# Kernel tuning notes

Measured on AMD Instinct MI355X. Metric: run time of the kernel, lower is better.

The kernel has to match this reference:

```python
"""Hybrid decoder block: one layer (DEPTH=1) of a parallel-branch hybrid trunk.

Inputs:
  x  (BATCH, SEQ, D_MODEL) residual stream
  c  (BATCH, D_MODEL) per-sequence conditioning vector (adaLN shift/scale/gate)
  plus all learned parameters (per-layer tensors carry a leading DEPTH axis).
Output:
  (BATCH, SEQ, D_MODEL) updated residual stream.

Per layer:
  1. mixer sub-layer: adaLN-modulated pre-RMSNorm -> ONE combined input projection whose
     columns are split among [HGRN2 q,f,i,g | SWA q,k,v | branch gates]; branch A = HGRN2
     gated linear recurrence with state expansion (chunkwise), branch B = sliding-window GQA
     (window 128) with learned sinks, QK-norm and shared T5 relative bias (banded blocks);
     each branch projected to D_MODEL, merged by per-channel sigmoid gates, then ONE output
     projection; adaLN-gated residual add.
  2. channel sub-layer: adaLN-modulated pre-RMSNorm -> squared-ReLU MLP -> adaLN-gated add.
"""
import math
import jax, jax.numpy as jnp
from jax import lax

D_MODEL = 2048
BATCH = 8
SEQ = 2048
DEPTH = 1

HG_HEADS = 8
HG_DK = 128
HG_DV = 128
HG_WIDTH = HG_HEADS * HG_DK
HG_CHUNK = 64

AT_HEADS = 16
AT_KV_HEADS = 4
AT_HEAD_DIM = 64
AT_GROUP = AT_HEADS // AT_KV_HEADS
AT_WIDTH = AT_HEADS * AT_HEAD_DIM
KV_WIDTH = AT_KV_HEADS * AT_HEAD_DIM
WINDOW = 128
BLOCK = 128

N_BUCKETS = 32
MAX_EXACT = N_BUCKETS // 2
MAX_DISTANCE = 128

D_FF = 4 * D_MODEL
N_BRANCH = 2
EPS = 1e-6
NEG_INF = -1e30

IN_WIDTH = 4 * HG_WIDTH + AT_WIDTH + 2 * KV_WIDTH + N_BRANCH * D_MODEL
IN_OFFSETS = (
    HG_WIDTH,
    2 * HG_WIDTH,
    3 * HG_WIDTH,
    4 * HG_WIDTH,
    4 * HG_WIDTH + AT_WIDTH,
    4 * HG_WIDTH + AT_WIDTH + KV_WIDTH,
    4 * HG_WIDTH + AT_WIDTH + 2 * KV_WIDTH,
    4 * HG_WIDTH + AT_WIDTH + 2 * KV_WIDTH + D_MODEL,
)


def rms_norm(x, g):
    xf = x.astype(jnp.float32)
    y = xf * lax.rsqrt(jnp.mean(xf * xf, axis=-1, keepdims=True) + EPS)
    return (y * g.astype(jnp.float32)).astype(x.dtype)


def modulate(h, shift, scale):
    return h * (1.0 + scale[:, None, :]) + shift[:, None, :]


def t5_causal_bucket(n):
    """n = query_pos - key_pos >= 0 (int32) -> bucket id in [0, N_BUCKETS)."""
    nf = jnp.maximum(n, 1).astype(jnp.float32)
    large = MAX_EXACT + (jnp.log(nf / MAX_EXACT) / math.log(MAX_DISTANCE / MAX_EXACT)
                         * (N_BUCKETS - MAX_EXACT)).astype(jnp.int32)
    large = jnp.minimum(large, N_BUCKETS - 1)
    return jnp.where(n < MAX_EXACT, n, large)


def band_geometry(n_blocks):
    """Banded layout: query block n (BLOCK rows) sees keys of blocks n-1 and n (2*BLOCK cols)."""
    i = jnp.arange(BLOCK, dtype=jnp.int32)[:, None]
    j = jnp.arange(2 * BLOCK, dtype=jnp.int32)[None, :]
    dist = i - j + BLOCK
    blk = jnp.arange(n_blocks, dtype=jnp.int32)[:, None, None]
    key_pos = blk * BLOCK - BLOCK + j
    mask = (dist >= 0) & (dist < WINDOW) & (key_pos >= 0)
    bucket = t5_causal_bucket(jnp.maximum(dist, 0))
    return mask, bucket


def hgrn2_chunkwise(q, log_f, k, v):
    """S_t = diag(f_t) S_{t-1} + k_t^T v_t (k_t = 1 - f_t), o_t = S_t^T q_t.
    q, log_f, k: (B, H, L, DK) float32; v: (B, H, L, DV) float32 -> (B, H, L, DV)."""
    B, H, L, DK = q.shape
    DV = v.shape[-1]
    C = HG_CHUNK
    N = L // C
    q = q.reshape(B, H, N, C, DK)
    k = k.reshape(B, H, N, C, DK)
    v = v.reshape(B, H, N, C, DV)
    b = jnp.cumsum(log_f.reshape(B, H, N, C, DK), axis=3)
    ref = b[:, :, :, C // 2 - 1:C // 2]
    b_last = b[:, :, :, C - 1:]
    scores = jnp.einsum('bhncd,bhnsd->bhncs', q * jnp.exp(b - ref), k * jnp.exp(ref - b))
    causal = jnp.tril(jnp.ones((C, C), dtype=bool))
    scores = jnp.where(causal, scores, 0.0)
    o = jnp.einsum('bhncs,bhnsv->bhncv', scores, v)
    upd = jnp.einsum('bhncd,bhncv->bhndv', k * jnp.exp(b_last - b), v)
    decay = jnp.exp(b_last[:, :, :, 0])

    def step(S, xs):
        dec, u = xs
        return dec[..., None] * S + u, S

    _, S_prev = lax.scan(step, jnp.zeros((B, H, DK, DV), q.dtype),
                         (jnp.moveaxis(decay, 2, 0), jnp.moveaxis(upd, 2, 0)))
    S_prev = jnp.moveaxis(S_prev, 0, 2)
    o = o + jnp.einsum('bhncd,bhndv->bhncv', q * jnp.exp(b), S_prev)
    return o.reshape(B, H, L, DV)


def sink_swa(q, k, v, sinks, rel_bias_table):
    """Sliding-window GQA with learned per-head sinks and T5 bias.
    q (B, L, AT_HEADS, D), k/v (B, L, AT_KV_HEADS, D) -> (B, L, AT_WIDTH)."""
    B, L = q.shape[0], q.shape[1]
    nb = L // BLOCK
    qb = q.reshape(B, nb, BLOCK, AT_KV_HEADS, AT_GROUP, AT_HEAD_DIM)

    def band(t):
        tb = t.reshape(B, nb, BLOCK, AT_KV_HEADS, AT_HEAD_DIM)
        prev = jnp.pad(tb, ((0, 0), (1, 0), (0, 0), (0, 0), (0, 0)))[:, :-1]
        return jnp.concatenate([prev, tb], axis=2)

    kk, vv = band(k), band(v)
    mask, bucket = band_geometry(nb)
    bias = jnp.transpose(rel_bias_table[bucket], (2, 0, 1)).astype(jnp.float32)
    bias = bias.reshape(AT_KV_HEADS, AT_GROUP, BLOCK, 2 * BLOCK)
    scale = AT_HEAD_DIM ** -0.5
    logits = jnp.einsum('bnqkgd,bnskd->bnkgqs', qb, kk).astype(jnp.float32) * scale + bias
    logits = jnp.where(mask[None, :, None, None], logits, NEG_INF)
    sink = jnp.broadcast_to(sinks.astype(jnp.float32).reshape(AT_KV_HEADS, AT_GROUP, 1, 1),
                            logits.shape[:-1] + (1,))
    p = jax.nn.softmax(jnp.concatenate([logits, sink], axis=-1), axis=-1)[..., :2 * BLOCK]
    o = jnp.einsum('bnkgqs,bnskd->bnqkgd', p.astype(vv.dtype), vv)
    return o.reshape(B, L, AT_WIDTH)


def setup_inputs(seed: int = 0) -> dict:
    key = jax.random.key(seed)
    ks = jax.random.split(key, 20)

    def nrm(k, shape, s):
        return jax.random.normal(k, shape, jnp.float32) * s

    return {
        "x": nrm(ks[0], (BATCH, SEQ, D_MODEL), 1.0),
        "c": nrm(ks[1], (BATCH, D_MODEL), 1.0),
        "w_ada": nrm(ks[2], (DEPTH, D_MODEL, 6 * D_MODEL), 0.5 * D_MODEL ** -0.5),
        "b_ada": nrm(ks[3], (DEPTH, 6 * D_MODEL), 0.02),
        "norm1_g": 1.0 + nrm(ks[4], (DEPTH, D_MODEL), 0.02),
        "norm2_g": 1.0 + nrm(ks[5], (DEPTH, D_MODEL), 0.02),
        "w_in": nrm(ks[6], (DEPTH, D_MODEL, IN_WIDTH), D_MODEL ** -0.5),
        "hg_lb_logits": nrm(ks[7], (DEPTH + 1, HG_WIDTH), 1.0),
        "hg_out_norm_g": 1.0 + nrm(ks[8], (DEPTH, HG_DV), 0.02),
        "q_norm_g": 1.0 + nrm(ks[9], (DEPTH, AT_HEAD_DIM), 0.02),
        "k_norm_g": 1.0 + nrm(ks[10], (DEPTH, AT_HEAD_DIM), 0.02),
        "attn_sinks": nrm(ks[11], (DEPTH, AT_HEADS), 1.0),
        "rel_bias_table": nrm(ks[12], (N_BUCKETS, AT_HEADS), 0.5),
        "w_branch_hg": nrm(ks[13], (DEPTH, HG_WIDTH, D_MODEL), HG_WIDTH ** -0.5),
        "w_branch_attn": nrm(ks[14], (DEPTH, AT_WIDTH, D_MODEL), AT_WIDTH ** -0.5),
        "w_out": nrm(ks[15], (DEPTH, D_MODEL, D_MODEL), D_MODEL ** -0.5),
        "w_ff1": nrm(ks[16], (DEPTH, D_MODEL, D_FF), D_MODEL ** -0.5),
        "w_ff2": nrm(ks[17], (DEPTH, D_FF, D_MODEL), D_FF ** -0.5),
    }


def reference(x, c, w_ada, b_ada, norm1_g, norm2_g, w_in, hg_lb_logits, hg_out_norm_g,
              q_norm_g, k_norm_g, attn_sinks, rel_bias_table, w_branch_hg, w_branch_attn,
              w_out, w_ff1, w_ff2):
    B, L, _ = x.shape
    lb_all = jnp.cumsum(jax.nn.softmax(hg_lb_logits.astype(jnp.float32), axis=0), axis=0)
    c_act = jax.nn.silu(c)
    for l in range(DEPTH):
        ada = c_act @ w_ada[l] + b_ada[l]
        shift1, scale1, gate1, shift2, scale2, gate2 = jnp.split(ada, 6, axis=-1)

        h = modulate(rms_norm(x, norm1_g[l]), shift1, scale1)
        proj = h @ w_in[l]
        hq, hf, hi, hg, aq, ak, av, gate_hg, gate_at = jnp.split(proj, IN_OFFSETS, axis=-1)

        lb = lb_all[l]
        f = lb + (1.0 - lb) * jax.nn.sigmoid(hf.astype(jnp.float32))
        log_f = jnp.log(f)

        def to_heads(t):
            return t.reshape(B, L, HG_HEADS, HG_DK).transpose(0, 2, 1, 3)

        o_hg = hgrn2_chunkwise(to_heads(jax.nn.silu(hq.astype(jnp.float32))), to_heads(log_f),
                               to_heads(1.0 - f), to_heads(hi.astype(jnp.float32)))
        o_hg = o_hg.transpose(0, 2, 1, 3).astype(x.dtype)
        o_hg = rms_norm(o_hg, hg_out_norm_g[l]) * jax.nn.silu(hg.reshape(B, L, HG_HEADS, HG_DV))
        o_hg = o_hg.reshape(B, L, HG_WIDTH)

        q = rms_norm(aq.reshape(B, L, AT_HEADS, AT_HEAD_DIM), q_norm_g[l])
        k = rms_norm(ak.reshape(B, L, AT_KV_HEADS, AT_HEAD_DIM), k_norm_g[l])
        v = av.reshape(B, L, AT_KV_HEADS, AT_HEAD_DIM)
        o_at = sink_swa(q, k, v, attn_sinks[l], rel_bias_table)

        merged = (jax.nn.sigmoid(gate_hg) * (o_hg @ w_branch_hg[l])
                  + jax.nn.sigmoid(gate_at) * (o_at @ w_branch_attn[l]))
        x = x + gate1[:, None, :] * (merged @ w_out[l])

        h2 = modulate(rms_norm(x, norm2_g[l]), shift2, scale2)
        ff = jnp.square(jax.nn.relu(h2 @ w_ff1[l])) @ w_ff2[l]
        x = x + gate2[:, None, :] * ff
    return x
```

## Files before the change

kernel.hip:

```cpp
#include <hip/hip_runtime.h>
#include <type_traits>
#include <cstdio>
#include <cstdint>

#ifndef GEMM_SP2
#define GEMM_SP2 true
#endif
#ifndef GEMM_ALIGN
#define GEMM_ALIGN true
#endif
#ifndef P2_WGM
#define P2_WGM 4
#endif
#ifndef P8_WGM
#define P8_WGM 8
#endif
#ifndef P56_WGM
#define P56_WGM 4
#endif
#ifndef P9_WGM
#define P9_WGM 4
#endif
#ifndef MK_N_LAUNCHES
#define MK_N_LAUNCHES 1
#endif

namespace lay {
constexpr size_t MiB = 1u << 20, AR = 48 * MiB, DR = 16 * MiB;
constexpr size_t X1 = AR - 1 * MiB, X2 = AR - 2 * MiB, X4 = AR - 4 * MiB, X8 = AR - 8 * MiB, X32 = AR - 32 * MiB, XB = AR - 16384;
constexpr size_t D4 = DR - 4 * MiB, D8 = DR - 8 * MiB;
template <class T> __device__ __forceinline__ T* boff(T* p, size_t bytes) { return (T*)((char*)p + bytes); }
template <class T> __device__ __forceinline__ const T* boff(const T* p, size_t bytes) { return (const T*)((const char*)p + bytes); }
}
namespace pg8 {
#define PG8_LAS __attribute__((address_space(3)))
typedef unsigned short bf16_t;
typedef short bf16x8 __attribute__((ext_vector_type(8)));
typedef float f32x4 __attribute__((ext_vector_type(4)));
typedef unsigned u32x4 __attribute__((ext_vector_type(4)));
typedef float f32x2 __attribute__((ext_vector_type(2)));
typedef __bf16 bf16x2_t __attribute__((ext_vector_type(2)));
constexpr int BM = 256, BK = 64, HALF = 128, HTB = HALF * BK * 2, STAGE_BYTES = 8 * HTB, NXCD = 8;

__host__ __device__ __forceinline__ int lds_byte(int r, int c) { const int st = (r >> 4) * 2 + (c >> 5), rr = r & 15, cc = c & 31, ob = rr * 64 + cc * 2; return st * 1024 + (ob ^ (((ob >> 9) & 1) << 5)); }
__host__ __device__ __forceinline__ void stage_rc(int b, int& R, int& C) { const int st = b / 1024, sb = b % 1024, swz = sb ^ (((sb >> 9) & 1) << 5); R = (st >> 1) * 16 + swz / 64; C = (st & 1) * 32 + (swz % 64) / 2; }
__host__ __device__ __forceinline__ int perm32(int rho) { const int n = rho >> 4, i = rho & 15; return 8 * (i >> 2) + 4 * n + (i & 3); }

__device__ __forceinline__ size_t blk_off(int row, int col, int nkt) { return ((size_t)(row >> 7) * nkt + (col >> 6)) * 16384 + lds_byte(row & 127, col & 63); }
struct Unit { int pm, pn, seg; };
struct Gemm { const bf16_t *A0, *A1, *B0, *B1; int K; size_t xa0, xa1;
    __device__ __forceinline__ const char* a(int seg, int pm) const { return (const char*)(seg ? A1 : A0) + (size_t)(pm >> 3) * (seg ? xa1 : xa0); }
    __device__ __forceinline__ const char* b(int seg) const { return (const char*)(seg ? B1 : B0); }
    __device__ __forceinline__ int nt(int) const { return K / BK; } };
struct Gemm4 { const bf16_t *Ag, *A2, *A3, *Bg0, *Bg1, *B2, *B3; int Kg, Kb; size_t xag, xa2, xa3;
    __device__ __forceinline__ const char* a(int seg, int pm) const { return (const char*)(seg < 2 ? Ag : (seg == 2 ? A2 : A3)) + (size_t)(pm >> 3) * (seg < 2 ? xag : (seg == 2 ? xa2 : xa3)); }
    __device__ __forceinline__ const char* b(int seg) const { return (const char*)(seg == 0 ? Bg0 : (seg == 1 ? Bg1 : (seg == 2 ? B2 : B3))); }
    __device__ __forceinline__ int nt(int seg) const { return (seg < 2 ? Kg : Kb) / BK; } };

struct StaticOrder {
    int nM, nN, nwg, G, c, WGM; bool flip;
    __device__ void init(int M, int N, int G_, int c_, int wgm = 8, bool flip_ = false) { nM = M / BM; nN = N / BM; nwg = nM * nN; G = G_; c = c_; WGM = wgm; flip = flip_; }
    __device__ bool tile(int i, Unit& u) const {
        const long L = (long)i * G + c; if (L >= nwg) return false;
        int wgid = (int)L; { const int q = nwg / NXCD, r = nwg % NXCD, xcd = wgid % NXCD, off = wgid / NXCD; wgid = (xcd < r ? xcd * (q + 1) : r * (q + 1) + (xcd - r) * q) + off; }
        const int nig = WGM * nN, gid = wgid / nig, fm = gid * WGM, gsz = (nM - fm) < WGM ? (nM - fm) : WGM;
        u.pm = fm + ((wgid % nig) % gsz); u.pn = (wgid % nig) / gsz; if (flip) u.pn = nN - 1 - u.pn; return true;
    }
    static constexpr int NSEG = 1;
    __device__ bool tl(int i, Unit& u) const { return tile(i, u); }
};
struct DualOrder {
    StaticOrder b;
    static constexpr int NSEG = 2;
    __device__ bool tl(int i, Unit& u) const { return b.tile(i, u); }
};
struct QuadOrder {
    StaticOrder b;
    static constexpr int NSEG = 4;
    __device__ bool tl(int i, Unit& u) const { return b.tile(i, u); }
};

__device__ __forceinline__ unsigned cvtpk(float lo, float hi) { f32x2 v = {lo, hi}; bf16x2_t b = __builtin_convertvector(v, bf16x2_t); return __builtin_bit_cast(unsigned, b); }
__device__ __forceinline__ float bflo(unsigned w) { return __uint_as_float(w << 16); }
__device__ __forceinline__ float bfhi(unsigned w) { return __uint_as_float(w & 0xffff0000u); }
__device__ __forceinline__ float fast_exp(float x) { return __builtin_amdgcn_exp2f(x * 1.4426950408889634f); }
__device__ __forceinline__ float sigmoidf_(float x) { return __builtin_amdgcn_rcpf(1.0f + fast_exp(-x)); }


struct EpiProj {
    static constexpr bool PERM = true;
    bf16_t *QH, *VH, *GH, *AQ, *AK, *VT, *GHG, *GAT; float* LOGF; const float* lb;
    __device__ __forceinline__ bool operator()(const f32x4 (&acc)[2][2][4][2], const Unit& u, int wr, int wc, int fr, int fq) const {
        const int pn = u.pn; const int row0 = u.pm * BM + wr * 64 + fr; const int cin = wc * 32 + 8 * fq;
        const size_t bb = (size_t)(u.pm >> 3);
        int mode, ldc, colt; bf16_t* base;
        if (pn < 4) { mode = 1; base = lay::boff(QH, bb * lay::X4); ldc = 1024; colt = pn * 256; }
        else if (pn < 8) { mode = 3; base = nullptr; ldc = 1024; colt = (pn - 4) * 256; }
        else if (pn < 12) { mode = 0; base = lay::boff(VH, bb * lay::X4); ldc = 1024; colt = (pn - 8) * 256; }
        else if (pn < 16) { mode = 1; base = lay::boff(GH, bb * lay::X4); ldc = 1024; colt = (pn - 12) * 256; }
        else if (pn < 20) { mode = 0; base = lay::boff(AQ, bb * lay::X4); ldc = 1024; colt = (pn - 16) * 256; }
        else if (pn == 20) { mode = 0; base = lay::boff(AK, bb * lay::X1); ldc = 256; colt = 0; }
        else if (pn == 21) { mode = 4; base = lay::boff(VT, bb * lay::X1); ldc = 0; colt = 0; }
        else if (pn < 30) { mode = 2; base = lay::boff(GHG, bb * lay::X8); ldc = 2048; colt = (pn - 22) * 256; }
        else { mode = 2; base = lay::boff(GAT, bb * lay::X8); ldc = 2048; colt = (pn - 30) * 256; }
        const int col0 = colt + cin;
        if (mode == 3) {
            f32x4 l0[2], l1[2];
#pragma unroll
            for (int bj = 0; bj < 2; ++bj) { l0[bj] = *(const f32x4*)(lb + col0 + bj * HALF); l1[bj] = *(const f32x4*)(lb + col0 + bj * HALF + 4); }
#pragma unroll
            for (int ai = 0; ai < 2; ++ai)
#pragma unroll
                for (int m = 0; m < 4; ++m) { float* rowp = lay::boff(LOGF, bb * lay::X8) + (size_t)(row0 + ai * HALF + m * 16) * 1024 + col0;
#pragma unroll
                    for (int bj = 0; bj < 2; ++bj) { const f32x4 v0 = acc[ai][bj][m][0], v1 = acc[ai][bj][m][1]; f32x4 o0, o1;
#pragma unroll
                        for (int e = 0; e < 4; ++e) { const float s0 = sigmoidf_(v0[e]), s1 = sigmoidf_(v1[e]);
                            o0[e] = __logf(l0[bj][e] + (1.0f - l0[bj][e]) * s0); o1[e] = __logf(l1[bj][e] + (1.0f - l1[bj][e]) * s1); }
                        *(f32x4*)(rowp + bj * HALF) = o0; *(f32x4*)(rowp + bj * HALF + 4) = o1; } }
            return false;
        }
        if (mode == 4) {
#pragma unroll
            for (int ai = 0; ai < 2; ++ai)
#pragma unroll
                for (int m = 0; m < 4; ++m) { const int row = row0 + ai * HALF + m * 16; const int b = row >> 11, t = row & 2047;
#pragma unroll
                    for (int bj = 0; bj < 2; ++bj) { const f32x4 v0 = acc[ai][bj][m][0], v1 = acc[ai][bj][m][1]; const int c = col0 + bj * HALF;
                        bf16_t* p = base + ((size_t)(b * 256 + c)) * 2048 + t;
                        const unsigned w0 = cvtpk(v0[0], v0[1]), w1 = cvtpk(v0[2], v0[3]), w2 = cvtpk(v1[0], v1[1]), w3 = cvtpk(v1[2], v1[3]);
                        p[0] = (bf16_t)w0; p[2048] = (bf16_t)(w0 >> 16); p[2 * 2048] = (bf16_t)w1; p[3 * 2048] = (bf16_t)(w1 >> 16);
                        p[4 * 2048] = (bf16_t)w2; p[5 * 2048] = (bf16_t)(w2 >> 16); p[6 * 2048] = (bf16_t)w3; p[7 * 2048] = (bf16_t)(w3 >> 16); } }
            return false;
        }
#pragma unroll
        for (int ai = 0; ai < 2; ++ai)
#pragma unroll
            for (int m = 0; m < 4; ++m) { bf16_t* rowp = base + (size_t)(row0 + ai * HALF + m * 16) * ldc + col0;
#pragma unroll
                for (int bj = 0; bj < 2; ++bj) { f32x4 v0 = acc[ai][bj][m][0], v1 = acc[ai][bj][m][1];
                    if (mode != 0) {
#pragma unroll
                        for (int e = 0; e < 4; ++e) { const float s0 = sigmoidf_(v0[e]), s1 = sigmoidf_(v1[e]); v0[e] = (mode == 1) ? v0[e] * s0 : s0; v1[e] = (mode == 1) ? v1[e] * s1 : s1; } }
                    u32x4 w; w.x = cvtpk(v0[0], v0[1]); w.y = cvtpk(v0[2], v0[3]); w.z = cvtpk(v1[0], v1[1]); w.w = cvtpk(v1[2], v1[3]);
                    *(u32x4*)(rowp + bj * HALF) = w; } }
        return false;
    }
};

struct EpiMerge {
    static constexpr bool PERM = true;
    const bf16_t *GHG, *GAT; bf16_t* OUT;
    __device__ __forceinline__ bool operator()(f32x4 (&acc)[2][2][4][2], const Unit& u, int wr, int wc, int fr, int fq) const {
        const int row0 = u.pm * BM + wr * 64 + fr, col0 = u.pn * BM + wc * 32 + 8 * fq;
        const bf16_t* GHG = lay::boff(this->GHG, (size_t)(u.pm >> 3) * lay::X8); const bf16_t* GAT = lay::boff(this->GAT, (size_t)(u.pm >> 3) * lay::X8); bf16_t* OUT = lay::boff(this->OUT, (size_t)(u.pm >> 3) * lay::X8);
        if (u.seg == 0) {
#pragma unroll
            for (int ai = 0; ai < 2; ++ai)
#pragma unroll
                for (int m = 0; m < 4; ++m) { const size_t off = (size_t)(row0 + ai * HALF + m * 16) * 2048 + col0;
#pragma unroll
                    for (int bj = 0; bj < 2; ++bj) {
                        const u32x4 ga = *(const u32x4*)(GAT + off + bj * HALF); const u32x4 gh = *(const u32x4*)(GHG + off + bj * HALF);
                        f32x4 r0, r1;
                        r0[0] = bflo(gh.x) * __builtin_amdgcn_rcpf(bflo(ga.x)); r0[1] = bfhi(gh.x) * __builtin_amdgcn_rcpf(bfhi(ga.x));
                        r0[2] = bflo(gh.y) * __builtin_amdgcn_rcpf(bflo(ga.y)); r0[3] = bfhi(gh.y) * __builtin_amdgcn_rcpf(bfhi(ga.y));
                        r1[0] = bflo(gh.z) * __builtin_amdgcn_rcpf(bflo(ga.z)); r1[1] = bfhi(gh.z) * __builtin_amdgcn_rcpf(bfhi(ga.z));
                        r1[2] = bflo(gh.w) * __builtin_amdgcn_rcpf(bflo(ga.w)); r1[3] = bfhi(gh.w) * __builtin_amdgcn_rcpf(bfhi(ga.w));
                        acc[ai][bj][m][0] *= r0; acc[ai][bj][m][1] *= r1; } }
            return true;
        }
#pragma unroll
        for (int ai = 0; ai < 2; ++ai)
#pragma unroll
            for (int m = 0; m < 4; ++m) { const size_t off = (size_t)(row0 + ai * HALF + m * 16) * 2048 + col0;
#pragma unroll
                for (int bj = 0; bj < 2; ++bj) {
                    const u32x4 ga = *(const u32x4*)(GAT + off + bj * HALF);
                    const f32x4 v0 = acc[ai][bj][m][0], v1 = acc[ai][bj][m][1];
                    u32x4 w; w.x = cvtpk(v0[0] * bflo(ga.x), v0[1] * bfhi(ga.x)); w.y = cvtpk(v0[2] * bflo(ga.y), v0[3] * bfhi(ga.y));
                    w.z = cvtpk(v1[0] * bflo(ga.z), v1[1] * bfhi(ga.z)); w.w = cvtpk(v1[2] * bflo(ga.w), v1[3] * bfhi(ga.w));
                    *(u32x4*)((char*)OUT + blk_off(row0 + ai * HALF + m * 16, col0 + bj * HALF, 2048 / 64)) = w; } }
        return false;
    }
};

struct EpiResGate {
    static constexpr bool PERM = true;
    const float* base; const bf16_t* delta; float* out; const float* gate; int gstride;
    __device__ __forceinline__ bool operator()(const f32x4 (&acc)[2][2][4][2], const Unit& u, int wr, int wc, int fr, int fq) const {
        const int row0 = u.pm * BM + wr * 64 + fr, col0 = u.pn * BM + wc * 32 + 8 * fq;
        const float* gp = gate + (size_t)(row0 >> 11) * gstride + col0;
        const bf16_t* delta = lay::boff(this->delta, (size_t)(u.pm >> 3) * lay::X8);
        f32x4 g0[2], g1[2];
#pragma unroll
        for (int bj = 0; bj < 2; ++bj) { g0[bj] = *(const f32x4*)(gp + bj * HALF); g1[bj] = *(const f32x4*)(gp + bj * HALF + 4); }
#ifndef EPI9_PF
#define EPI9_PF 1
#endif
        f32x4 xb0[2][2][2], xb1[2][2][2]; u32x4 xd[2][2][2];
        auto ld = [&](int k, int s) __attribute__((always_inline)) {
#pragma unroll
            for (int mm = 0; mm < 2; ++mm) { const size_t off = (size_t)(row0 + (k >> 1) * HALF + ((k & 1) * 2 + mm) * 16) * 2048 + col0;
#pragma unroll
                for (int bj = 0; bj < 2; ++bj) { xb0[s][mm][bj] = __builtin_nontemporal_load((const f32x4*)(base + off + bj * HALF)); xb1[s][mm][bj] = __builtin_nontemporal_load((const f32x4*)(base + off + bj * HALF + 4));
                    xd[s][mm][bj] = *(const u32x4*)(delta + off + bj * HALF); } } };
        auto cs = [&](int k, int s) __attribute__((always_inline)) {
#pragma unroll
            for (int mm = 0; mm < 2; ++mm) { const int ai = k >> 1, m = (k & 1) * 2 + mm; const size_t off = (size_t)(row0 + ai * HALF + m * 16) * 2048 + col0;
#pragma unroll
                for (int bj = 0; bj < 2; ++bj) { const u32x4 dv = xd[s][mm][bj];
                    const f32x4 d0 = (f32x4){bflo(dv.x), bfhi(dv.x), bflo(dv.y), bfhi(dv.y)}, d1 = (f32x4){bflo(dv.z), bfhi(dv.z), bflo(dv.w), bfhi(dv.w)};
                    *(f32x4*)(out + off + bj * HALF) = (xb0[s][mm][bj] + d0) + g0[bj] * acc[ai][bj][m][0]; *(f32x4*)(out + off + bj * HALF + 4) = (xb1[s][mm][bj] + d1) + g1[bj] * acc[ai][bj][m][1]; } } };
#define SB9 __builtin_amdgcn_sched_barrier(0)
        if (EPI9_PF == 0) { ld(0, 0); SB9; cs(0, 0); SB9; ld(1, 0); SB9; cs(1, 0); SB9; ld(2, 0); SB9; cs(2, 0); SB9; ld(3, 0); SB9; cs(3, 0); SB9; }
        else {
            ld(0, 0); SB9; cs(0, 0); SB9; ld(1, 1); ld(2, 0); SB9; cs(1, 1); SB9; ld(3, 1); SB9; cs(2, 0); SB9; cs(3, 1); SB9; }
#undef SB9
        return false;
    }
};

struct EpiMerge4 {
    static constexpr bool PERM = true;
    bf16_t* SCR; bf16_t* OUT;
    __device__ __forceinline__ bool operator()(f32x4 (&acc)[2][2][4][2], const Unit& u, int wr, int wc, int fr, int fq) const {
        const int row0 = u.pm * BM + wr * 64 + fr, col0 = u.pn * BM + wc * 32 + 8 * fq;
        unsigned zo = 0; asm volatile("" : "+v"(zo));
        u32x4* sc = (u32x4*)((char*)SCR + zo) + (wr * 4 + wc) * 64 + fq * 16 + fr;
        if (u.seg < 2) {
            u32x4* dst = sc + u.seg * 8192;
#pragma unroll
            for (int ai = 0; ai < 2; ++ai)
#pragma unroll
                for (int m = 0; m < 4; ++m)
#pragma unroll
                    for (int bj = 0; bj < 2; ++bj) { f32x4 v0 = acc[ai][bj][m][0], v1 = acc[ai][bj][m][1];
#pragma unroll
                        for (int e = 0; e < 4; ++e) { v0[e] = sigmoidf_(v0[e]); v1[e] = sigmoidf_(v1[e]); }
                        u32x4 w; w.x = cvtpk(v0[0], v0[1]); w.y = cvtpk(v0[2], v0[3]); w.z = cvtpk(v1[0], v1[1]); w.w = cvtpk(v1[2], v1[3]);
                        dst[((ai * 4 + m) * 2 + bj) * 512] = w; }
            return false;
        }
        if (u.seg == 2) {
#pragma unroll
            for (int ai = 0; ai < 2; ++ai) {
                u32x4 gh[4][2], ga[4][2];
#pragma unroll
                for (int m = 0; m < 4; ++m)
#pragma unroll
                    for (int bj = 0; bj < 2; ++bj) { const int pc = ((ai * 4 + m) * 2 + bj) * 512; gh[m][bj] = sc[pc]; ga[m][bj] = sc[8192 + pc]; }
#pragma unroll
                for (int m = 0; m < 4; ++m)
#pragma unroll
                    for (int bj = 0; bj < 2; ++bj) { const u32x4 h = gh[m][bj], a = ga[m][bj];
                        f32x4 r0, r1;
                        r0[0] = bflo(h.x) * __builtin_amdgcn_rcpf(bflo(a.x)); r0[1] = bfhi(h.x) * __builtin_amdgcn_rcpf(bfhi(a.x));
                        r0[2] = bflo(h.y) * __builtin_amdgcn_rcpf(bflo(a.y)); r0[3] = bfhi(h.y) * __builtin_amdgcn_rcpf(bfhi(a.y));
                        r1[0] = bflo(h.z) * __builtin_amdgcn_rcpf(bflo(a.z)); r1[1] = bfhi(h.z) * __builtin_amdgcn_rcpf(bfhi(a.z));
                        r1[2] = bflo(h.w) * __builtin_amdgcn_rcpf(bflo(a.w)); r1[3] = bfhi(h.w) * __builtin_amdgcn_rcpf(bfhi(a.w));
                        acc[ai][bj][m][0] *= r0; acc[ai][bj][m][1] *= r1; }
                asm volatile("" : "+v"(acc[ai][0][0][0]), "+v"(acc[ai][0][0][1]), "+v"(acc[ai][0][1][0]), "+v"(acc[ai][0][1][1]), "+v"(acc[ai][0][2][0]), "+v"(acc[ai][0][2][1]), "+v"(acc[ai][0][3][0]), "+v"(acc[ai][0][3][1]),
                                  "+v"(acc[ai][1][0][0]), "+v"(acc[ai][1][0][1]), "+v"(acc[ai][1][1][0]), "+v"(acc[ai][1][1][1]), "+v"(acc[ai][1][2][0]), "+v"(acc[ai][1][2][1]), "+v"(acc[ai][1][3][0]), "+v"(acc[ai][1][3][1]) :: "memory");
            }
            return true;
        }
        char* outb = (char*)OUT + (size_t)(u.pm >> 3) * lay::X8;
        u32x4 gav[2][4][2];
#pragma unroll
        for (int ai = 0; ai < 2; ++ai)
#pragma unroll
            for (int m = 0; m < 4; ++m)
#pragma unroll
                for (int bj = 0; bj < 2; ++bj) gav[ai][m][bj] = sc[8192 + ((ai * 4 + m) * 2 + bj) * 512];
        __builtin_amdgcn_sched_barrier(0);
#pragma unroll
        for (int ai = 0; ai < 2; ++ai)
#pragma unroll
            for (int m = 0; m < 4; ++m)
#pragma unroll
                for (int bj = 0; bj < 2; ++bj) { const u32x4 ga = gav[ai][m][bj];
                    const f32x4 v0 = acc[ai][bj][m][0], v1 = acc[ai][bj][m][1];
                    u32x4 w; w.x = cvtpk(v0[0] * bflo(ga.x), v0[1] * bfhi(ga.x)); w.y = cvtpk(v0[2] * bflo(ga.y), v0[3] * bfhi(ga.y));
                    w.z = cvtpk(v1[0] * bflo(ga.z), v1[1] * bfhi(ga.z)); w.w = cvtpk(v1[2] * bflo(ga.w), v1[3] * bfhi(ga.w));
                    *(u32x4*)(outb + blk_off(row0 + ai * HALF + m * 16, col0 + bj * HALF, 2048 / 64)) = w; }
        __builtin_amdgcn_sched_barrier(0);
        return false;
    }
};

struct EpiDelta {
    static constexpr bool PERM = true;
    bf16_t* O; const float* gate; int gstride;
    __device__ __forceinline__ bool operator()(const f32x4 (&acc)[2][2][4][2], const Unit& u, int wr, int wc, int fr, int fq) const {
        const int row0 = u.pm * BM + wr * 64 + fr, col0 = u.pn * BM + wc * 32 + 8 * fq;
        const float* gp = gate + (size_t)(row0 >> 11) * gstride + col0;
        f32x4 g0[2], g1[2];
#pragma unroll
        for (int bj = 0; bj < 2; ++bj) { g0[bj] = *(const f32x4*)(gp + bj * HALF); g1[bj] = *(const f32x4*)(gp + bj * HALF + 4); }
#pragma unroll
        for (int ai = 0; ai < 2; ++ai)
#pragma unroll
            for (int m = 0; m < 4; ++m) { bf16_t* rowp = lay::boff(O, (size_t)(u.pm >> 3) * lay::X8) + (size_t)(row0 + ai * HALF + m * 16) * 2048 + col0;
#pragma unroll
                for (int bj = 0; bj < 2; ++bj) { const f32x4 v0 = acc[ai][bj][m][0] * g0[bj], v1 = acc[ai][bj][m][1] * g1[bj];
                    u32x4 w; w.x = cvtpk(v0[0], v0[1]); w.y = cvtpk(v0[2], v0[3]); w.z = cvtpk(v1[0], v1[1]); w.w = cvtpk(v1[2], v1[3]);
                    *(u32x4*)(rowp + bj * HALF) = w; } }
        return false;
    }
};

struct EpiRelu2 {
    static constexpr bool PERM = true;
    bf16_t* O; int ldc;
    __device__ __forceinline__ bool operator()(const f32x4 (&acc)[2][2][4][2], const Unit& u, int wr, int wc, int fr, int fq) const {
        const int row0 = u.pm * BM + wr * 64 + fr, col0 = u.pn * BM + wc * 32 + 8 * fq;
#pragma unroll
        for (int ai = 0; ai < 2; ++ai)
#pragma unroll
            for (int m = 0; m < 4; ++m) { const int row = row0 + ai * HALF + m * 16;
#pragma unroll
                for (int bj = 0; bj < 2; ++bj) { f32x4 v0 = acc[ai][bj][m][0], v1 = acc[ai][bj][m][1];
#pragma unroll
                    for (int e = 0; e < 4; ++e) { const float r0 = fmaxf(v0[e], 0.f), r1 = fmaxf(v1[e], 0.f); v0[e] = r0 * r0; v1[e] = r1 * r1; }
                    u32x4 w; w.x = cvtpk(v0[0], v0[1]); w.y = cvtpk(v0[2], v0[3]); w.z = cvtpk(v1[0], v1[1]); w.w = cvtpk(v1[2], v1[3]);
                    __builtin_nontemporal_store(w, (u32x4*)((char*)O + (size_t)(u.pm >> 3) * lay::X32 + blk_off(row, col0 + bj * HALF, ldc / 64))); } }
        return false;
    }
};

template <class Epi, class Sched, bool ALIGN_EPI = false, bool SP2 = false, bool BLKB = true, bool BLKA = true, class GemmT = Gemm>
__device__ __forceinline__ void gemm_phase(PG8_LAS unsigned char* lds, const GemmT g, const Sched& S, const Epi& E) {
    const int tid = threadIdx.x, wid = __builtin_amdgcn_readfirstlane(tid >> 6), lane = tid & 63, wr = wid >> 2, wc = wid & 3, fr = lane & 15, fq = lane >> 4;
    static_assert(BLKA && BLKB, "operands are stored in LDS-image order");
    unsigned voffA[2], voffB[2];
#pragma unroll
    for (int i = 0; i < 2; ++i) { int R, C; stage_rc(tid * 16 + i * 8192, R, C); const int Rb = Epi::PERM ? ((R & ~31) + perm32(R & 31)) : R;
        (void)R; (void)C; (void)Rb; voffA[i] = (unsigned)(tid * 16 + i * 8192); voffB[i] = (unsigned)(tid * 16 + i * 8192); }
    const size_t kstep = BLKA ? (size_t)16384 : (size_t)(BK * 2);
    const size_t kstepB = BLKB ? (size_t)16384 : (size_t)(BK * 2);
    const unsigned ldsw = (unsigned)wid * 1024u;
    const int aoff = lds_byte(wr * 64 + fr, fq * 8), boff = lds_byte(wc * 32 + fr, fq * 8);
#define PG8_SA(b, h) (((b) * 2 + (h)) * HTB)
#define PG8_SB(b, h) ((4 + (b) * 2 + (h)) * HTB)
#define PG8_STAGE(bufoff, gbase, voff) do { _Pragma("unroll") for (int _i = 0; _i < 2; ++_i) \
        __builtin_amdgcn_global_load_lds((const unsigned*)((const char*)(gbase) + (voff)[_i]), (PG8_LAS unsigned*)(lds + (bufoff) + ldsw + _i * 8192), 16, 0, 0); } while (0)
#define PG8_LDA(dst, b, h) do { _Pragma("unroll") for (int m = 0; m < 4; ++m) _Pragma("unroll") for (int k = 0; k < 2; ++k) dst[m][k] = *(const PG8_LAS bf16x8*)(lds + PG8_SA(b, h) + aoff + m * 2048 + k * 1024); } while (0)
#define PG8_LDB(dst, b, h) do { _Pragma("unroll") for (int n = 0; n < 2; ++n) _Pragma("unroll") for (int k = 0; k < 2; ++k) dst[n][k] = *(const PG8_LAS bf16x8*)(lds + PG8_SB(b, h) + boff + n * 2048 + k * 1024); } while (0)
#define PG8_MMA(ai, bj, At, Bt) do { __builtin_amdgcn_s_setprio(1); _Pragma("unroll") for (int m = 0; m < 4; ++m) _Pragma("unroll") for (int n = 0; n < 2; ++n) _Pragma("unroll") for (int k = 0; k < 2; ++k) \
        acc[ai][bj][m][n] = __builtin_amdgcn_mfma_f32_16x16x32_bf16(Bt[n][k], At[m][k], acc[ai][bj][m][n], 0, 0, 0); __builtin_amdgcn_s_setprio(0); } while (0)
#define PG8_WAIT_V(n) asm volatile("s_waitcnt vmcnt(" #n ")" ::: "memory")
#define PG8_WAIT_L(n) asm volatile("s_waitcnt lgkmcnt(" #n ")" ::: "memory")
#define PG8_BAR __builtin_amdgcn_s_barrier()
#define PG8_SCHED __builtin_amdgcn_sched_barrier(0)
    Unit cur, nxt; int ti = 0;
    if (!S.tl(0, cur)) return;
    cur.seg = 0;
    f32x4 acc[2][2][4][2];
#pragma unroll
    for (int a = 0; a < 2; ++a)
#pragma unroll
        for (int b = 0; b < 2; ++b)
#pragma unroll
            for (int m = 0; m < 4; ++m)
#pragma unroll
                for (int n = 0; n < 2; ++n) acc[a][b][m][n] = (f32x4){0.f, 0.f, 0.f, 0.f};
    bf16x8 At[4][2], B0[2][2], B1[2][2];
    const char* cA; const char* cB;
    { const size_t hstep = (size_t)g.nt(0) * 16384;
    cA = g.a(0, cur.pm) + (size_t)cur.pm * (2 * hstep); cB = g.b(0) + (size_t)cur.pn * (2 * hstep);
    if constexpr (SP2) {
        PG8_STAGE(PG8_SB(0, 0), cB, voffB); PG8_STAGE(PG8_SB(0, 1), cB + hstep, voffB); PG8_STAGE(PG8_SA(0, 0), cA, voffA); PG8_STAGE(PG8_SA(0, 1), cA + hstep, voffA);
        if (wr == 1) PG8_BAR;
        PG8_WAIT_V(2); PG8_BAR;
        PG8_STAGE(PG8_SB(1, 0), cB + kstepB, voffB); PG8_STAGE(PG8_SA(1, 0), cA + kstep, voffA); PG8_STAGE(PG8_SB(1, 1), cB + hstep + kstepB, voffB);
        PG8_WAIT_V(6); PG8_BAR;
    } else {
        PG8_STAGE(PG8_SB(0, 0), cB, voffB); PG8_STAGE(PG8_SA(0, 0), cA, voffA); PG8_STAGE(PG8_SB(0, 1), cB + hstep, voffB); PG8_STAGE(PG8_SA(0, 1), cA + hstep, voffA);
        if (wr == 1) PG8_BAR;
        PG8_WAIT_V(4); PG8_BAR;
        PG8_STAGE(PG8_SB(1, 0), cB + kstepB, voffB); PG8_STAGE(PG8_SA(1, 0), cA + kstep, voffA); PG8_STAGE(PG8_SB(1, 1), cB + hstep + kstepB, voffB);
        PG8_WAIT_V(6); PG8_BAR;
    } }
    auto unit = [&](auto segc) __attribute__((always_inline)) -> bool {
        constexpr int SEG = decltype(segc)::value, NXS = (SEG + 1) % Sched::NSEG;
        bool has_next = true;
        if constexpr (SEG + 1 < Sched::NSEG) nxt = cur; else has_next = S.tl(ti + 1, nxt);
        const int nt = g.nt(SEG), nnt = g.nt(NXS); const size_t hstep = (size_t)nt * 16384, nhstep = (size_t)nnt * 16384;
        const char* nA = has_next ? g.a(NXS, nxt.pm) + (size_t)nxt.pm * (2 * nhstep) : cA; const char* nB = has_next ? g.b(NXS) + (size_t)nxt.pn * (2 * nhstep) : cB;
        for (int t = 0; t < nt; t += 2) {
            const bool last = (t == nt - 2);
            const char* a1 = cA + (size_t)(t + 1) * kstep;
            const char* a2 = last ? nA : cA + (size_t)(t + 2) * kstep; const char* b2 = last ? nB : cB + (size_t)(t + 2) * kstepB;
            const char* a3 = a2 + kstep; const char* b3 = b2 + kstepB;
            const size_t h2 = last ? nhstep : hstep;
            if constexpr (SP2) {
            PG8_LDB(B0, 0, 0); PG8_LDB(B1, 0, 1); PG8_SCHED; PG8_LDA(At, 0, 0); PG8_STAGE(PG8_SA(1, 1), a1 + hstep, voffA);
            PG8_WAIT_V(8); PG8_WAIT_L(0); PG8_BAR; PG8_MMA(0, 0, At, B0); PG8_MMA(0, 1, At, B1); PG8_BAR; PG8_SCHED;
            PG8_LDA(At, 0, 1); PG8_STAGE(PG8_SB(0, 0), b2, voffB); PG8_STAGE(PG8_SB(0, 1), b2 + h2, voffB); PG8_STAGE(PG8_SA(0, 0), a2, voffA);
            PG8_WAIT_V(8); PG8_WAIT_L(0); PG8_BAR; PG8_MMA(1, 0, At, B0); PG8_MMA(1, 1, At, B1); PG8_BAR; PG8_SCHED;
            PG8_LDB(B0, 1, 0); PG8_LDB(B1, 1, 1); PG8_SCHED; PG8_LDA(At, 1, 0); PG8_STAGE(PG8_SA(0, 1), a2 + h2, voffA);
            PG8_WAIT_V(8); PG8_WAIT_L(0); PG8_BAR; PG8_MMA(0, 0, At, B0); PG8_MMA(0, 1, At, B1); PG8_BAR; PG8_SCHED;
            PG8_LDA(At, 1, 1); PG8_STAGE(PG8_SB(1, 0), b3, voffB); PG8_STAGE(PG8_SB(1, 1), b3 + h2, voffB); PG8_STAGE(PG8_SA(1, 0), a3, voffA);
            PG8_WAIT_V(8); PG8_WAIT_L(0); PG8_BAR; PG8_MMA(1, 0, At, B0); PG8_MMA(1, 1, At, B1); PG8_BAR; PG8_SCHED;
            } else {
            PG8_LDB(B0, 0, 0); PG8_SCHED; PG8_LDA(At, 0, 0); PG8_STAGE(PG8_SA(1, 1), a1 + hstep, voffA);
            PG8_WAIT_L(8); PG8_BAR; PG8_WAIT_L(0); PG8_MMA(0, 0, At, B0); PG8_BAR; PG8_SCHED;
            PG8_LDB(B1, 0, 1); PG8_STAGE(PG8_SB(0, 0), b2, voffB);
            PG8_BAR; PG8_WAIT_L(0); PG8_MMA(0, 1, At, B1); PG8_BAR;
            PG8_LDA(At, 0, 1); PG8_STAGE(PG8_SA(0, 0), a2, voffA);
            PG8_BAR; PG8_WAIT_L(0); PG8_MMA(1, 0, At, B0); PG8_BAR; PG8_SCHED;
            PG8_STAGE(PG8_SB(0, 1), b2 + h2, voffB);
            PG8_WAIT_V(6); PG8_BAR; PG8_MMA(1, 1, At, B1); PG8_BAR;
            PG8_LDB(B0, 1, 0); PG8_SCHED; PG8_LDA(At, 1, 0); PG8_STAGE(PG8_SA(0, 1), a2 + h2, voffA);
            PG8_WAIT_L(8); PG8_BAR; PG8_WAIT_L(0); PG8_MMA(0, 0, At, B0); PG8_BAR; PG8_SCHED;
            PG8_LDB(B1, 1, 1); PG8_STAGE(PG8_SB(1, 0), b3, voffB);
            PG8_BAR; PG8_WAIT_L(0); PG8_MMA(0, 1, At, B1); PG8_BAR;
            PG8_LDA(At, 1, 1); PG8_STAGE(PG8_SA(1, 0), a3, voffA);
            PG8_BAR; PG8_WAIT_L(0); PG8_MMA(1, 0, At, B0); PG8_BAR; PG8_SCHED;
            PG8_STAGE(PG8_SB(1, 1), b3 + h2, voffB);
            PG8_WAIT_V(6); PG8_BAR; PG8_MMA(1, 1, At, B1); PG8_BAR;
            }
        }
        if constexpr (ALIGN_EPI) { if (wr == 0) PG8_BAR; }
        Unit u = cur; u.seg = SEG;
        const bool keep = E(acc, u, wr, wc, fr, fq);
        if (!has_next) return false;
        if (!keep) {
#pragma unroll
        for (int a = 0; a < 2; ++a)
#pragma unroll
            for (int b = 0; b < 2; ++b)
#pragma unroll
                for (int m = 0; m < 4; ++m)
#pragma unroll
                    for (int n = 0; n < 2; ++n) acc[a][b][m][n] = (f32x4){0.f, 0.f, 0.f, 0.f};
        }
        cur = nxt; cA = nA; cB = nB; if constexpr (SEG + 1 == Sched::NSEG) ++ti;
        if constexpr (ALIGN_EPI) { if (wr == 1) PG8_BAR; }
        return true;
    };
    for (;;) {
        if (!unit(std::integral_constant<int, 0>{})) break;
        if constexpr (Sched::NSEG > 1) { if (!unit(std::integral_constant<int, 1>{})) break; }
        if constexpr (Sched::NSEG > 2) { if (!unit(std::integral_constant<int, 2>{})) break; if (!unit(std::integral_constant<int, 3>{})) break; }
    }
    PG8_WAIT_V(0);
    if constexpr (!ALIGN_EPI) { if (wr == 0) PG8_BAR; }
    PG8_BAR;
#undef PG8_SA
#undef PG8_SB
#undef PG8_STAGE
#undef PG8_LDA
#undef PG8_LDB
#undef PG8_MMA
#undef PG8_WAIT_V
#undef PG8_WAIT_L
#undef PG8_BAR
#undef PG8_SCHED
}
}

constexpr int NWAVES = 8;
constexpr int BATCH = 8, SEQ = 2048, DM = 2048, M = BATCH * SEQ;
constexpr int HGW = 1024, ATW = 1024, KVW = 256, INW = 4 * HGW + ATW + 2 * KVW + 2 * DM;
constexpr int DFF = 4 * DM;
constexpr float EPS = 1e-6f;
constexpr int N_PHASES = 10;

constexpr size_t MiB = 1u << 20;
constexpr size_t WS_CTL = 0, CTL_ZERO_BYTES = 128 * 1024;
constexpr size_t WS_ADA = 1 * MiB;
constexpr size_t WS_LB = WS_ADA + 512 * 1024;
constexpr size_t WS_BT = WS_LB + 4096;
constexpr size_t WS_WIN = 2 * MiB, WS_WBH = 40 * MiB, WS_WBA = 44 * MiB, WS_WOUT = 48 * MiB, WS_WFF1 = 56 * MiB, WS_WFF2 = 88 * MiB;
constexpr size_t WS_ARENA = 120 * MiB;
constexpr size_t AO_QH = 0, AO_VH = 4 * MiB, AO_LOGF = 8 * MiB, AO_GH = 16 * MiB, AO_AQ = 20 * MiB, AO_AK = 24 * MiB, AO_VT = 25 * MiB, AO_XN = 26 * MiB, AO_GSCR = 34 * MiB, AO_SLOC = 42 * MiB, AO_BSEG = 44 * MiB;
constexpr size_t AO_MERGED = 0;
constexpr size_t AO_H = 0, AO_XN2 = 32 * MiB, AO_D1 = 40 * MiB;
constexpr size_t WS_END = 504 * MiB;
constexpr int CW_BAR = 4096;
constexpr int CW_XCC = 15360;

constexpr int RING_OFF = 0, RING_BYTES = 131072;
constexpr int P0_SCR = 16640;
constexpr int LDSCTL_OFF = 8 * P0_SCR, MISC_OFF = LDSCTL_OFF + 320;
static_assert(LDSCTL_OFF >= RING_BYTES, "lds map");
constexpr int LDS_BYTES = 147456;

#define GAS __attribute__((address_space(1)))
#define LAS __attribute__((address_space(3)))
typedef unsigned short bf16;
typedef unsigned v4u __attribute__((ext_vector_type(4)));
typedef unsigned v2u __attribute__((ext_vector_type(2)));
typedef float f32x4 __attribute__((ext_vector_type(4)));
typedef float f32x16 __attribute__((ext_vector_type(16)));
typedef short bf16x8 __attribute__((ext_vector_type(8)));
typedef short s16x4 __attribute__((ext_vector_type(4)));
#define LDS_WAIT() asm volatile("s_waitcnt lgkmcnt(0)" ::: "memory")
using pg8::cvtpk; using pg8::bflo; using pg8::bfhi; using pg8::fast_exp;
__device__ __forceinline__ unsigned f2bf(float f) { return pg8::cvtpk(f, 0.f) & 0xffffu; }
__device__ __forceinline__ float bf2f(unsigned short h) { return __uint_as_float((unsigned)h << 16); }

#define XB_TMO      128
#define XB_XCNT(j)  (256  + 64 * (j))
#define XB_XSUB(j)  (1280 + 64 * (j))
#define XB_XGEN(j)  (2304 + 64 * (j))
#define XB_TOP      3328
#define XB_TOPGEN   3392
#define XCD_BAR_WORDS 3456
#define XB_SPIN_CAP (1u << 18)
__device__ __forceinline__ unsigned xb_ld(unsigned* p)              { return __hip_atomic_load(p, __ATOMIC_RELAXED, __HIP_MEMORY_SCOPE_AGENT); }
__device__ __forceinline__ unsigned xb_add(unsigned* p, unsigned v) { return __hip_atomic_fetch_add(p, v, __ATOMIC_RELAXED, __HIP_MEMORY_SCOPE_AGENT); }
__device__ __forceinline__ unsigned xb_xcc_id() { return (unsigned)__builtin_amdgcn_s_getreg((3 << 11) | 20) & 0xFu; }
#define XB_SPIN(cond, bar) do { unsigned _sp = 0; while (cond) { __builtin_amdgcn_s_sleep(1); \
    if ((++_sp & 255u) == 0u) { if (xb_ld(&(bar)[XB_TMO])) break; if (_sp > XB_SPIN_CAP) { atomicAdd(&(bar)[XB_TMO], 1u); break; } } } } while (0)
struct XcdBarrier { unsigned* bar; unsigned x; volatile LAS unsigned* st; };
__device__ __forceinline__ XcdBarrier xcd_barrier_post(unsigned* bar, volatile LAS unsigned* st) {
    XcdBarrier b; b.bar = bar; b.x = xb_xcc_id(); b.st = st;
    if (threadIdx.x == 0) (void)xb_add(&bar[XB_XCNT(b.x)], 1u);
    return b;
}
__device__ __forceinline__ void xcd_barrier_complete(unsigned* bar, unsigned x, unsigned& nloc, unsigned& nx) {
    const unsigned G = gridDim.x * gridDim.y * gridDim.z;
    unsigned sum, cnt, mine, sp = 0u;
    for (;;) {
        sum = 0u; cnt = 0u; mine = 0u;
#pragma unroll
        for (unsigned j = 0; j < 16; ++j) { const unsigned c = xb_ld(&bar[XB_XCNT(j)]); sum += c; cnt += (c > 0u) ? 1u : 0u; mine = (j == x) ? c : mine; }
        if (sum == G) break;
        __builtin_amdgcn_s_sleep(1);
        if ((++sp & 255u) == 0u) { if (xb_ld(&bar[XB_TMO])) break; if (sp > XB_SPIN_CAP) { atomicAdd(&bar[XB_TMO], 1u); break; } }
    }
    nloc = mine > 0u ? mine : 1u; nx = cnt > 0u ? cnt : 1u;
}
__device__ __forceinline__ void xcd_barrier(const XcdBarrier& b) {
    asm volatile("s_waitcnt vmcnt(0)" ::: "memory");
    __syncthreads();
    if (threadIdx.x == 0) {
        unsigned* bar = b.bar;
        __builtin_amdgcn_s_waitcnt(0);
        unsigned nloc = b.st[0], nx = b.st[1];
        if (nloc == 0u) { xcd_barrier_complete(bar, b.x, nloc, nx); b.st[0] = nloc; b.st[1] = nx; }
        const unsigned old = xb_add(&bar[XB_XSUB(b.x)], 1u);
        const unsigned gen = old / nloc;
        if (old + 1u == (gen + 1u) * nloc) {
            __builtin_amdgcn_fence(__ATOMIC_RELEASE, "agent");
            asm volatile("s_waitcnt vmcnt(0)" ::: "memory");
            const unsigned og = xb_add(&bar[XB_TOP], 1u);
            const unsigned tg = og / nx;
            if (og + 1u == (tg + 1u) * nx) xb_add(&bar[XB_TOPGEN], 1u);
            else XB_SPIN(xb_ld(&bar[XB_TOPGEN]) == tg, bar);
            __builtin_amdgcn_fence(__ATOMIC_ACQUIRE, "agent");
            xb_add(&bar[XB_XGEN(b.x)], 1u);
            asm volatile("s_waitcnt vmcnt(0)" ::: "memory");
        } else {
            XB_SPIN(xb_ld(&bar[XB_XGEN(b.x)]) == gen, bar);
            __builtin_amdgcn_fence(__ATOMIC_ACQUIRE, "agent");
            asm volatile("s_waitcnt vmcnt(0)" ::: "memory");
        }
    }
    __syncthreads();
}

__device__ __forceinline__ void xcd_barrier_local(const XcdBarrier& b) {
    asm volatile("s_waitcnt vmcnt(0)" ::: "memory");
    __syncthreads();
    if (threadIdx.x == 0) {
        unsigned* bar = b.bar;
        __builtin_amdgcn_s_waitcnt(0);
        unsigned nloc = b.st[0], nx = b.st[1];
        if (nloc == 0u) { xcd_barrier_complete(bar, b.x, nloc, nx); b.st[0] = nloc; b.st[1] = nx; }
        const unsigned old = xb_add(&bar[XB_XSUB(b.x)], 1u);
        const unsigned gen = old / nloc;
        if (old + 1u == (gen + 1u) * nloc) xb_add(&bar[XB_XGEN(b.x)], 1u);
        else XB_SPIN(xb_ld(&bar[XB_XGEN(b.x)]) == gen, bar);
        __builtin_amdgcn_fence(__ATOMIC_ACQUIRE, "agent");
        asm volatile("s_waitcnt vmcnt(0)" ::: "memory");
    }
    __syncthreads();
}

__device__ __forceinline__ unsigned xcd_barrier_local_arrive(const XcdBarrier& b) {
    asm volatile("s_waitcnt vmcnt(0)" ::: "memory");
    __syncthreads();
    unsigned tok = ~0u;
    if (threadIdx.x == 0) {
        unsigned* bar = b.bar;
        __builtin_amdgcn_s_waitcnt(0);
        unsigned nloc = b.st[0], nx = b.st[1];
        if (nloc == 0u) { xcd_barrier_complete(bar, b.x, nloc, nx); b.st[0] = nloc; b.st[1] = nx; }
        const unsigned old = xb_add(&bar[XB_XSUB(b.x)], 1u);
        const unsigned gen = old / nloc;
        if (old + 1u == (gen + 1u) * nloc) xb_add(&bar[XB_XGEN(b.x)], 1u); else tok = gen;
    }
    return tok;
}
__device__ __forceinline__ void xcd_barrier_local_wait(const XcdBarrier& b, unsigned tok) {
    if (threadIdx.x == 0) {
        unsigned* bar = b.bar;
        if (tok != ~0u) XB_SPIN(xb_ld(&bar[XB_XGEN(b.x)]) == tok, bar);
        __builtin_amdgcn_fence(__ATOMIC_ACQUIRE, "agent");
        asm volatile("s_waitcnt vmcnt(0)" ::: "memory");
    }
    __syncthreads();
}

__device__ __forceinline__ float wave_sum(float v) {
#pragma unroll
    for (int o = 1; o < 64; o <<= 1) v += __shfl_xor(v, o);
    return v;
}

struct Args { const float* in[18]; float* out; unsigned char* ws; int ph_lo, ph_hi, li, pad; };

struct TileD { const float* src; unsigned char* dst; int N, nh; };
__device__ __forceinline__ void tile_load(const TileD& d, f32x4 (&v)[16], int lane) {
    const int lr = lane >> 4, lc = 4 * (lane & 15);
#pragma unroll
    for (int i = 0; i < 16; ++i) v[i] = __builtin_nontemporal_load((const GAS f32x4*)(d.src + (size_t)(4 * i + lr) * d.N + lc));
}
__device__ __forceinline__ void tile_store(const TileD& d, const f32x4 (&v)[16], LAS float* scr, int lane) {
    const int lr = lane >> 4, lc = 4 * (lane & 15);
#pragma unroll
    for (int i = 0; i < 16; ++i) { LAS float* p = scr + (4 * i + lr) * 65 + lc; p[0] = v[i][0]; p[1] = v[i][1]; p[2] = v[i][2]; p[3] = v[i][3]; }
    LDS_WAIT(); asm volatile("" ::: "memory");
    const int c = lane & 7;
#pragma unroll
    for (int j = 0; j < 8; ++j) { const int n = (lane >> 3) + 8 * j; const LAS float* sp = scr + (8 * c) * 65 + n;
        v4u o; o.x = cvtpk(sp[0 * 65], sp[1 * 65]); o.y = cvtpk(sp[2 * 65], sp[3 * 65]); o.z = cvtpk(sp[4 * 65], sp[5 * 65]); o.w = cvtpk(sp[6 * 65], sp[7 * 65]);
        const int nn = d.nh + n, x = nn & 31, slot = (nn & ~31) + 16 * ((x >> 2) & 1) + 4 * (x >> 3) + (x & 3);
        *(GAS v4u*)(d.dst + pg8::lds_byte(slot, 8 * c)) = o; }
    LDS_WAIT(); asm volatile("" ::: "memory");
}
template <class D> __device__ __forceinline__ void transpose_items(const D& desc, int first, int stride, int end, LAS float* scr, int lane) {
    if (first >= end) return;
    const int last = first + ((end - 1 - first) / stride) * stride;
    f32x4 va[16], vb[16];
    int it = first; TileD a = desc(it), b; tile_load(a, va, lane);
    for (;;) {
        const int i2 = it + stride; b = desc(i2 < end ? i2 : last); tile_load(b, vb, lane);
        tile_store(a, va, scr, lane);
        if (i2 >= end) break;
        it = i2 + stride; a = desc(it < end ? it : last); tile_load(a, va, lane);
        tile_store(b, vb, scr, lane);
        if (it >= end) break;
    }
}
struct DescWin { const float* w; bf16* wt;
    __device__ __forceinline__ TileD operator()(int it) const { const int kb = it / (INW / 64), nb = it % (INW / 64); return TileD{w + (size_t)(64 * kb) * INW + 64 * nb, (unsigned char*)wt + ((size_t)(nb >> 1) * (DM / 64) + kb) * 16384, INW, (nb & 1) * 64}; } };
struct DescRest { const float *w_bh, *w_ba, *w_out, *w_ff1, *w_ff2; bf16 *WBH, *WBA, *WOUT, *WFF1, *WFF2;
    static constexpr int I_BH = (HGW / 64) * (DM / 64), I_OUT = (DM / 64) * (DM / 64), I_F1 = (DM / 64) * (DFF / 64), I_F2 = (DFF / 64) * (DM / 64), NITEMS = 2 * I_BH + I_OUT + I_F1 + I_F2;
    __device__ __forceinline__ TileD operator()(int it) const {
        const float* w; bf16* wt; int K, N, r = it;
        if (r < I_BH) { w = w_bh; wt = WBH; K = HGW; N = DM; }
        else if ((r -= I_BH) < I_BH) { w = w_ba; wt = WBA; K = ATW; N = DM; }
        else if ((r -= I_BH) < I_OUT) { w = w_out; wt = WOUT; K = DM; N = DM; }
        else if ((r -= I_OUT) < I_F1) { w = w_ff1; wt = WFF1; K = DM; N = DFF; }
        else { r -= I_F1; w = w_ff2; wt = WFF2; K = DFF; N = DM; }
        const int nblk = N / 64, kb = r / nblk, nb = r % nblk;
        return TileD{w + (size_t)(64 * kb) * N + 64 * nb, (unsigned char*)wt + ((size_t)(nb >> 1) * (K / 64) + kb) * 16384, N, (nb & 1) * 64}; } };

__device__ __forceinline__ void p0_ada(LAS unsigned char* lds, const float* c, const float* w_ada, const float* b_ada, float* ada, int blk, int tid) {
    LAS float* cact = (LAS float*)lds;
    LAS float* red = (LAS float*)(lds + 65536);
    for (int i = tid; i < 8 * 2048; i += 512) { const int b = i >> 11, k = i & 2047; const float x = c[i]; cact[k * 8 + b] = x * pg8::sigmoidf_(x); }
    __syncthreads();
    const int cq = tid & 15, kg = tid >> 4;
    f32x4 acc[8];
#pragma unroll
    for (int b = 0; b < 8; ++b) acc[b] = (f32x4){0.f, 0.f, 0.f, 0.f};
    const float* wp = w_ada + (size_t)kg * 12288 + 64 * blk + 4 * cq;
#pragma unroll 8
    for (int i = 0; i < 64; ++i) {
        const f32x4 w = __builtin_nontemporal_load((const f32x4*)(wp + (size_t)i * 32 * 12288));
        const int k = kg + 32 * i;
        const f32x4 c0 = *(const LAS f32x4*)(cact + k * 8), c1 = *(const LAS f32x4*)(cact + k * 8 + 4);
        acc[0] += w * c0[0]; acc[1] += w * c0[1]; acc[2] += w * c0[2]; acc[3] += w * c0[3];
        acc[4] += w * c1[0]; acc[5] += w * c1[1]; acc[6] += w * c1[2]; acc[7] += w * c1[3];
    }
#pragma unroll
    for (int b = 0; b < 8; ++b) *(LAS f32x4*)(red + (kg * 8 + b) * 64 + 4 * cq) = acc[b];
    __syncthreads();
    { const int b = tid >> 6, col = tid & 63; float s = 0.f;
#pragma unroll 8
      for (int g = 0; g < 32; ++g) s += red[(g * 8 + b) * 64 + col];
      ada[b * 12288 + 64 * blk + col] = s + b_ada[64 * blk + col]; }
    __syncthreads();
}

template <bool DELTA>
__device__ __forceinline__ void norm_rows(const float* src, const bf16* delta, const float* g, const float* shift, const float* scale, bf16* dst, int bx, int wave, int lane) {
    const int b = bx & 7, r0 = (bx >> 3) * NWAVES + wave;
    const float* shb = shift + b * 12288; const float* scb = scale + b * 12288;
    constexpr bool HOIST = !DELTA;
    f32x4 gm[8], shv[8];
    if constexpr (HOIST) {
#pragma unroll
    for (int j = 0; j < 8; ++j) { const int col = 4 * lane + 256 * j; gm[j] = *(const f32x4*)(g + col) * (*(const f32x4*)(scb + col) + 1.0f); shv[j] = *(const f32x4*)(shb + col); } }
    for (int k = 0; k < 8; k += 2) {
        const int m0 = b * SEQ + r0 + 256 * k, m1 = m0 + 256;
        const GAS f32x4* x0 = (const GAS f32x4*)(src + (size_t)m0 * DM) + lane; const GAS f32x4* x1 = (const GAS f32x4*)(src + (size_t)m1 * DM) + lane;
        f32x4 v0[8], v1[8];
#pragma unroll
        for (int j = 0; j < 8; ++j) { v0[j] = __builtin_nontemporal_load(&x0[64 * j]); v1[j] = __builtin_nontemporal_load(&x1[64 * j]); }
        if (DELTA) {
            const GAS v2u* d0 = (const GAS v2u*)(delta + (size_t)m0 * DM) + lane; const GAS v2u* d1 = (const GAS v2u*)(delta + (size_t)m1 * DM) + lane;
            v2u e0[8], e1[8];
#pragma unroll
            for (int j = 0; j < 8; ++j) { e0[j] = d0[64 * j]; e1[j] = d1[64 * j]; }
#pragma unroll
            for (int j = 0; j < 8; ++j) { v0[j].x += bflo(e0[j].x); v0[j].y += bfhi(e0[j].x); v0[j].z += bflo(e0[j].y); v0[j].w += bfhi(e0[j].y);
                                          v1[j].x += bflo(e1[j].x); v1[j].y += bfhi(e1[j].x); v1[j].z += bflo(e1[j].y); v1[j].w += bfhi(e1[j].y); }
        }
        float s0 = 0.f, s1 = 0.f;
#pragma unroll
        for (int j = 0; j < 8; ++j) { s0 += (v0[j].x * v0[j].x + v0[j].y * v0[j].y) + (v0[j].z * v0[j].z + v0[j].w * v0[j].w); s1 += (v1[j].x * v1[j].x + v1[j].y * v1[j].y) + (v1[j].z * v1[j].z + v1[j].w * v1[j].w); }
        const float ra = rsqrtf(wave_sum(s0) * (1.f / DM) + EPS), rb = rsqrtf(wave_sum(s1) * (1.f / DM) + EPS);
        GAS unsigned char* o0 = (GAS unsigned char*)dst + ((size_t)(m0 >> 7) * (DM / 64)) * 16384; GAS unsigned char* o1 = (GAS unsigned char*)dst + ((size_t)(m1 >> 7) * (DM / 64)) * 16384;
#pragma unroll
        for (int j = 0; j < 8; ++j) { const int col = 4 * lane + 256 * j;
            f32x4 gmj, shj;
            if constexpr (HOIST) { gmj = gm[j]; shj = shv[j]; } else { gmj = *(const f32x4*)(g + col) * (*(const f32x4*)(scb + col) + 1.0f); shj = *(const f32x4*)(shb + col); }
            const f32x4 ya = (v0[j] * ra) * gmj + shj, yb = (v1[j] * rb) * gmj + shj;
            v2u wa, wb; wa.x = cvtpk(ya.x, ya.y); wa.y = cvtpk(ya.z, ya.w); wb.x = cvtpk(yb.x, yb.y); wb.y = cvtpk(yb.z, yb.w);
            *(GAS v2u*)(o0 + (size_t)(col >> 6) * 16384 + pg8::lds_byte(m0 & 127, col & 63)) = wa; *(GAS v2u*)(o1 + (size_t)(col >> 6) * 16384 + pg8::lds_byte(m1 & 127, col & 63)) = wb; }
    }
}

namespace hg {
constexpr int QS = 144, TS = 80;
constexpr int OFF_QT = 0, OFF_KT = 64 * QS * 2, OFF_KTT = 2 * OFF_KT, OFF_VT = OFF_KTT + 128 * TS * 2, OFF_P = OFF_VT + 128 * TS * 2, OFF_ST = OFF_P + 64 * TS * 2, OFF_SEG = OFF_ST + 128 * QS * 2, OFF_FAC = OFF_SEG + 4096, LDS_END = OFF_FAC + 1536;
static_assert(LDS_END <= RING_BYTES, "hgrn lds");
__device__ __forceinline__ bf16x8 ldfrag(const LAS unsigned char* base, int row, int stride, int k) { return *(const LAS bf16x8*)(base + (row * stride + k) * 2); }
#define MFMA16(a, b, c) __builtin_amdgcn_mfma_f32_16x16x32_bf16((a), (b), (c), 0, 0, 0)
typedef float f32x2 __attribute__((ext_vector_type(2)));

__device__ __forceinline__ void hgrn_seg(LAS unsigned char* lds, int bh, int j, const bf16* QH, const float* LOGF, const bf16* VH, bf16* OLOC, bf16* QC, float* SLOC, float* BSEG) {
    const int tid = threadIdx.x, lane = tid & 63, w = __builtin_amdgcn_readfirstlane(tid >> 6);
    const int b = bh >> 3, h = bh & 7;
    const int d0 = 2 * lane;
    const int l15 = lane & 15, lq = lane >> 4;
    LAS float* SEG = (LAS float*)(lds + OFF_SEG); LAS float* FAC = (LAS float*)(lds + OFF_FAC);
    const size_t colh = (size_t)h * 128;
    const size_t rowb = (size_t)b * SEQ + (size_t)j * 512;
    f32x2 lf[8]; unsigned qv[8], vv[8];
    { const size_t base = (rowb + 8 * w) * 1024 + colh + d0;
#pragma unroll
      for (int i = 0; i < 8; ++i) { lf[i] = *(const f32x2*)(LOGF + base + (size_t)i * 1024); qv[i] = *(const unsigned*)(QH + base + (size_t)i * 1024); vv[i] = *(const unsigned*)(VH + base + (size_t)i * 1024); } }
    f32x4 S[8];
#pragma unroll
    for (int i = 0; i < 8; ++i) S[i] = (f32x4){0.f, 0.f, 0.f, 0.f};
    const int tt = w & 3, vh = w >> 2;
    f32x2 coff = (f32x2){0.f, 0.f};

    for (int n = 0; n < 8; ++n) {
        { f32x2 run = (f32x2){0.f, 0.f};
#pragma unroll
          for (int i = 0; i < 8; ++i) run += lf[i];
          *(LAS f32x2*)(SEG + w * 128 + d0) = run; }
        __syncthreads();
        {
            f32x2 off = (f32x2){0.f, 0.f}, ref = (f32x2){0.f, 0.f}, blast = (f32x2){0.f, 0.f};
#pragma unroll
            for (int k = 0; k < 8; ++k) { const f32x2 sk = *(const LAS f32x2*)(SEG + k * 128 + d0); if (k < w) off += sk; if (k < 4) ref += sk; blast += sk; }
            if (w == 0) {
                *(LAS f32x2*)(FAC + d0) = (f32x2){fast_exp(ref.x), fast_exp(ref.y)};
                *(LAS f32x2*)(FAC + 128 + d0) = (f32x2){fast_exp(blast.x), fast_exp(blast.y)};
                *(LAS f32x2*)(FAC + 256 + d0) = (f32x2){fast_exp(blast.x - ref.x), fast_exp(blast.y - ref.y)}; }
            const float X0 = fast_exp(ref.x + coff.x), X1 = fast_exp(ref.y + coff.y);
            coff += blast;
            unsigned kA[4], kB[4], vA[4], vB[4];
            float E0 = fast_exp(off.x - ref.x), E1 = fast_exp(off.y - ref.y);
            bf16* qcp = QC + (rowb + 64 * n + 8 * w) * 1024 + colh + d0;
#pragma unroll
            for (int i = 0; i < 8; i += 2) {
                float kt[2][2];
#pragma unroll
                for (int e = 0; e < 2; ++e) {
                    const float f0 = fast_exp(lf[i + e].x), f1 = fast_exp(lf[i + e].y);
                    E0 *= f0; E1 *= f1;
                    const float q0 = bflo(qv[i + e]) * E0, q1 = bfhi(qv[i + e]) * E1;
                    kt[e][0] = (1.0f - f0) * __builtin_amdgcn_rcpf(E0); kt[e][1] = (1.0f - f1) * __builtin_amdgcn_rcpf(E1);
                    const int t = 8 * w + i + e;
                    *(LAS unsigned*)(lds + OFF_QT + (t * QS + d0) * 2) = cvtpk(q0, q1);
                    *(LAS unsigned*)(lds + OFF_KT + (t * QS + d0) * 2) = cvtpk(kt[e][0], kt[e][1]);
                    *(unsigned*)(qcp + (size_t)(i + e) * 1024) = cvtpk(q0 * X0, q1 * X1);
                }
                kA[i >> 1] = cvtpk(kt[0][0], kt[1][0]); kB[i >> 1] = cvtpk(kt[0][1], kt[1][1]);
                vA[i >> 1] = (vv[i] & 0xffffu) | (vv[i + 1] << 16); vB[i >> 1] = (vv[i] >> 16) | (vv[i + 1] & 0xffff0000u);
            }
            *(LAS v4u*)(lds + OFF_KTT + (d0 * TS + 8 * w) * 2) = (v4u){kA[0], kA[1], kA[2], kA[3]};
            *(LAS v4u*)(lds + OFF_KTT + ((d0 + 1) * TS + 8 * w) * 2) = (v4u){kB[0], kB[1], kB[2], kB[3]};
            *(LAS v4u*)(lds + OFF_VT + (d0 * TS + 8 * w) * 2) = (v4u){vA[0], vA[1], vA[2], vA[3]};
            *(LAS v4u*)(lds + OFF_VT + ((d0 + 1) * TS + 8 * w) * 2) = (v4u){vB[0], vB[1], vB[2], vB[3]};
        }
        { const int nn = (n + 1 < 8) ? n + 1 : n;
          const size_t base = (rowb + 64 * nn + 8 * w) * 1024 + colh + d0;
#pragma unroll
            for (int i = 0; i < 8; ++i) { lf[i] = *(const f32x2*)(LOGF + base + (size_t)i * 1024); qv[i] = *(const unsigned*)(QH + base + (size_t)i * 1024); vv[i] = *(const unsigned*)(VH + base + (size_t)i * 1024); } }
        __syncthreads();
        {
            const int ti = w >> 1;
#pragma unroll
            for (int jj = 0; jj < 2; ++jj) { const int si = 2 * (w & 1) + jj; f32x4 a = (f32x4){0.f, 0.f, 0.f, 0.f};
                if (si <= ti) {
#pragma unroll
                    for (int ks = 0; ks < 4; ++ks) a = MFMA16(ldfrag(lds + OFF_KT, 16 * si + l15, QS, 32 * ks + 8 * lq), ldfrag(lds + OFF_QT, 16 * ti + l15, QS, 32 * ks + 8 * lq), a); }
                const int t = 16 * ti + l15, s0 = 16 * si + 4 * lq;
                v2u pw; pw.x = cvtpk(s0 <= t ? a[0] : 0.f, s0 + 1 <= t ? a[1] : 0.f); pw.y = cvtpk(s0 + 2 <= t ? a[2] : 0.f, s0 + 3 <= t ? a[3] : 0.f);
                *(LAS v2u*)(lds + OFF_P + (t * TS + s0) * 2) = pw; }
#pragma unroll
            for (int dt = 0; dt < 8; ++dt) { const f32x4 e = *(const LAS f32x4*)(FAC + 16 * dt + 4 * lq);
                S[dt] = S[dt] * e;
                v2u sw; sw.x = cvtpk(S[dt][0], S[dt][1]); sw.y = cvtpk(S[dt][2], S[dt][3]);
                *(LAS v2u*)(lds + OFF_ST + ((16 * w + l15) * QS + 16 * dt + 4 * lq) * 2) = sw; }
        }
        __syncthreads();
        {
            f32x4 o[4];
#pragma unroll
            for (int vt = 0; vt < 4; ++vt) o[vt] = (f32x4){0.f, 0.f, 0.f, 0.f};
#pragma unroll
            for (int ks = 0; ks < 2; ++ks) { const bf16x8 pb = ldfrag(lds + OFF_P, 16 * tt + l15, TS, 32 * ks + 8 * lq);
#pragma unroll
                for (int vt = 0; vt < 4; ++vt) o[vt] = MFMA16(ldfrag(lds + OFF_VT, 16 * (4 * vh + vt) + l15, TS, 32 * ks + 8 * lq), pb, o[vt]); }
#pragma unroll
            for (int ks = 0; ks < 4; ++ks) { const bf16x8 qb = ldfrag(lds + OFF_QT, 16 * tt + l15, QS, 32 * ks + 8 * lq);
#pragma unroll
                for (int vt = 0; vt < 4; ++vt) o[vt] = MFMA16(ldfrag(lds + OFF_ST, 16 * (4 * vh + vt) + l15, QS, 32 * ks + 8 * lq), qb, o[vt]); }
#pragma unroll
            for (int ks = 0; ks < 2; ++ks) { const bf16x8 vb = ldfrag(lds + OFF_VT, 16 * w + l15, TS, 32 * ks + 8 * lq);
#pragma unroll
                for (int dt = 0; dt < 8; ++dt) S[dt] = MFMA16(ldfrag(lds + OFF_KTT, 16 * dt + l15, TS, 32 * ks + 8 * lq), vb, S[dt]); }
#pragma unroll
            for (int dt = 0; dt < 8; ++dt) S[dt] = S[dt] * *(const LAS f32x4*)(FAC + 256 + 16 * dt + 4 * lq);
            bf16* op = OLOC + (rowb + 64 * n + 16 * tt + l15) * 1024 + colh + 64 * vh + 4 * lq;
#pragma unroll
            for (int vt = 0; vt < 4; ++vt) { v2u wv; wv.x = cvtpk(o[vt][0], o[vt][1]); wv.y = cvtpk(o[vt][2], o[vt][3]); *(v2u*)(op + 16 * vt) = wv; }
        }
    }
    { float* sp = SLOC + ((size_t)(bh * 4 + j) * 128 + 16 * w + l15) * 128 + 4 * lq;
#pragma unroll
      for (int dt = 0; dt < 8; ++dt) *(f32x4*)(sp + 16 * dt) = S[dt];
      if (w == 0) *(f32x2*)(BSEG + (size_t)(bh * 4 + j) * 128 + d0) = coff; }
    __syncthreads();
}

constexpr int OFF_SI = 0;
__device__ __forceinline__ void hgrn_fix(LAS unsigned char* lds, int bh, int j, const bf16* OLOC, const bf16* QC, const float* SLOC, const float* BSEG, const bf16* GH, const float* gout, bf16* OHG) {
    const int tid = threadIdx.x, lane = tid & 63, w = __builtin_amdgcn_readfirstlane(tid >> 6);
    const int b = bh >> 3, h = bh & 7;
    const int l15 = lane & 15, lq = lane >> 4;
    const size_t colh = (size_t)h * 128;
    const size_t rowb = (size_t)b * SEQ + (size_t)j * 512;
    if (j > 0) {
        const int v = tid >> 2, dq = 32 * (tid & 3);
        f32x4 a[8];
        { const float* sp = SLOC + ((size_t)(bh * 4) * 128 + v) * 128 + dq;
#pragma unroll
          for (int i = 0; i < 8; ++i) a[i] = *(const f32x4*)(sp + 4 * i); }
        for (int sg = 1; sg < j; ++sg) {
            const float* sp = SLOC + ((size_t)(bh * 4 + sg) * 128 + v) * 128 + dq; const float* bp = BSEG + (size_t)(bh * 4 + sg) * 128 + dq;
#pragma unroll
            for (int i = 0; i < 8; ++i) { const f32x4 bs = *(const f32x4*)(bp + 4 * i), sl = *(const f32x4*)(sp + 4 * i);
                a[i][0] = a[i][0] * fast_exp(bs[0]) + sl[0]; a[i][1] = a[i][1] * fast_exp(bs[1]) + sl[1]; a[i][2] = a[i][2] * fast_exp(bs[2]) + sl[2]; a[i][3] = a[i][3] * fast_exp(bs[3]) + sl[3]; }
        }
#pragma unroll
        for (int i = 0; i < 8; i += 2) { v4u wv; wv.x = cvtpk(a[i][0], a[i][1]); wv.y = cvtpk(a[i][2], a[i][3]); wv.z = cvtpk(a[i + 1][0], a[i + 1][1]); wv.w = cvtpk(a[i + 1][2], a[i + 1][3]);
            *(LAS v4u*)(lds + OFF_SI + (v * QS + dq + 4 * i) * 2) = wv; }
    }
    __syncthreads();
    f32x4 gg[8];
#pragma unroll
    for (int vt = 0; vt < 8; ++vt) gg[vt] = *(const f32x4*)(gout + 16 * vt + 4 * lq);
#define FIX_LOAD(I4, OL, GT, QB) do { const size_t rb_ = (rowb + 64 * w + 16 * (I4) + l15) * 1024 + colh; \
        _Pragma("unroll") for (int vt = 0; vt < 8; ++vt) { OL[vt] = *(const v2u*)(OLOC + rb_ + 16 * vt + 4 * lq); GT[vt] = *(const v2u*)(GH + rb_ + 16 * vt + 4 * lq); } \
        if (j > 0) { _Pragma("unroll") for (int ks = 0; ks < 4; ++ks) QB[ks] = *(const bf16x8*)(QC + rb_ + 32 * ks + 8 * lq); } } while (0)
#define FIX_PROC(I4, OL, GT, QB) do { const int t = 64 * w + 16 * (I4) + l15; \
        f32x4 o[8]; \
        _Pragma("unroll") for (int vt = 0; vt < 8; ++vt) o[vt] = (f32x4){0.f, 0.f, 0.f, 0.f}; \
        if (j > 0) { _Pragma("unroll") for (int ks = 0; ks < 4; ++ks) { _Pragma("unroll") for (int vt = 0; vt < 8; ++vt) o[vt] = MFMA16(ldfrag(lds + OFF_SI, 16 * vt + l15, QS, 32 * ks + 8 * lq), QB[ks], o[vt]); } } \
        float ss = 0.f; \
        _Pragma("unroll") for (int vt = 0; vt < 8; ++vt) { o[vt][0] += bflo(OL[vt].x); o[vt][1] += bfhi(OL[vt].x); o[vt][2] += bflo(OL[vt].y); o[vt][3] += bfhi(OL[vt].y); \
            ss += (o[vt][0] * o[vt][0] + o[vt][1] * o[vt][1]) + (o[vt][2] * o[vt][2] + o[vt][3] * o[vt][3]); } \
        ss += __shfl_xor(ss, 16); ss += __shfl_xor(ss, 32); \
        const float r = rsqrtf(ss * (1.f / 128.f) + EPS); \
        _Pragma("unroll") for (int vt = 0; vt < 8; ++vt) { v2u wv; \
            wv.x = cvtpk(o[vt][0] * r * gg[vt][0] * bflo(GT[vt].x), o[vt][1] * r * gg[vt][1] * bfhi(GT[vt].x)); \
            wv.y = cvtpk(o[vt][2] * r * gg[vt][2] * bflo(GT[vt].y), o[vt][3] * r * gg[vt][3] * bfhi(GT[vt].y)); \
            *(v2u*)((char*)OHG + pg8::blk_off((int)(rowb + t), (int)colh + 16 * vt + 4 * lq, HGW / 64)) = wv; } } while (0)
    { v2u olA[8], gtA[8], olB[8], gtB[8]; bf16x8 qbA[4], qbB[4];
      FIX_LOAD(0, olA, gtA, qbA); FIX_LOAD(1, olB, gtB, qbB);
      FIX_PROC(0, olA, gtA, qbA); FIX_LOAD(2, olA, gtA, qbA);
      FIX_PROC(1, olB, gtB, qbB); FIX_LOAD(3, olB, gtB, qbB);
      FIX_PROC(2, olA, gtA, qbA);
      FIX_PROC(3, olB, gtB, qbB); }
#undef FIX_LOAD
#undef FIX_PROC
    __syncthreads();
}
}

namespace at {
#define MFMA32(a, b, c) __builtin_amdgcn_mfma_f32_32x32x16_bf16((a), (b), (c), 0, 0, 0)
__device__ __forceinline__ int crow(int r, int hi) { return (r & 3) + 8 * (r >> 2) + 4 * hi; }
constexpr float NEG = -1e30f;
constexpr float L2E = 1.4426950408889634f;
constexpr int KS = 72, VS = 264;
constexpr int OFF_K = 0, OFF_V = 256 * KS * 2  , OFF_BT = OFF_V + 64 * VS * 2  , BTS = 192, OFF_QK = OFF_BT + 16 * BTS * 4, LDS_END = OFF_QK + 256;
static_assert(LDS_END <= RING_BYTES, "attn lds");
__device__ __forceinline__ void attn_unit(LAS unsigned char* lds, int unit, const bf16* AQ, const bf16* AK, const bf16* VT, bf16* OAT, const float* qg, const float* kg, const float* sinks) {
    const int tid = threadIdx.x, lane = tid & 63, r = lane & 31, hh = lane >> 5, w = __builtin_amdgcn_readfirstlane(tid >> 6);
    const int nq = unit & 15, kvh = (unit >> 4) & 3, b = unit >> 6;
    const int kbase = 128 * (nq - 1);
    v4u qraw[4];
    { const int g0 = w >> 1, h0 = kvh * 4 + g0, qi0 = 2 * (w & 1);
      const bf16* qp = AQ + (size_t)(b * SEQ + 128 * nq + 32 * qi0 + r) * 1024 + h0 * 64 + 8 * hh;
#pragma unroll
      for (int ks = 0; ks < 4; ++ks) qraw[ks] = *(const v4u*)(qp + 16 * ks); }
    const float sink_raw = sinks[kvh * 4 + (w >> 1)];
    { const int c = tid & 7, cv = tid & 31;
      v4u kraw[4], vraw[4];
#pragma unroll
      for (int p = 0; p < 4; ++p) { const int key = 64 * p + (tid >> 3); const int kk = (kbase + key) < 0 ? 0 : (kbase + key);
          kraw[p] = *(const v4u*)(AK + (size_t)(b * SEQ + kk) * 256 + kvh * 64 + 8 * c); }
#pragma unroll
      for (int p = 0; p < 4; ++p) { const int d = 16 * p + (tid >> 5); const int tk = (kbase + 8 * cv) < 0 ? 0 : (kbase + 8 * cv);
          vraw[p] = *(const v4u*)(VT + (size_t)((b * 4 + kvh) * 64 + d) * SEQ + tk); }
      __builtin_amdgcn_sched_barrier(0);
#pragma unroll
      for (int p = 0; p < 4; ++p) { const int key = 64 * p + (tid >> 3); const v4u raw = kraw[p];
          float ss = 0.f;
#pragma unroll
          for (int e = 0; e < 4; ++e) { const float a0 = bflo(raw[e]), a1 = bfhi(raw[e]); ss += a0 * a0 + a1 * a1; }
          ss += __shfl_xor(ss, 1); ss += __shfl_xor(ss, 2); ss += __shfl_xor(ss, 4);
          const float rk = rsqrtf(ss * (1.f / 64.f) + EPS);
          v4u o;
#pragma unroll
          for (int e = 0; e < 4; ++e) o[e] = cvtpk(bflo(raw[e]) * rk, bfhi(raw[e]) * rk);
          *(LAS v4u*)(lds + OFF_K + (key * KS + 8 * c) * 2) = o; }
#pragma unroll
      for (int p = 0; p < 4; ++p) { const int d = 16 * p + (tid >> 5); *(LAS v4u*)(lds + OFF_V + (d * VS + 8 * cv) * 2) = vraw[p]; } }
    __syncthreads();
    const int g = w >> 1, h = kvh * 4 + g;
    const LAS float* qk = (const LAS float*)(lds + OFF_QK);
    const float sink = sink_raw * L2E;
    const LAS float* btl = (const LAS float*)(lds + OFF_BT) + h * BTS + r - 4 * hh;
#pragma unroll 1
    for (int qq = 0; qq < 2; ++qq) {
        const int qi = 2 * (w & 1) + qq;
        const int t0 = 128 * nq + 32 * qi;
        const int kt_lo = (nq == 0) ? 4 - qi : 0;
        bf16x8 qf[4];
        { v4u raw[4]; float ss = 0.f;
#pragma unroll
          for (int ks = 0; ks < 4; ++ks) { raw[ks] = qraw[ks];
#pragma unroll
              for (int e = 0; e < 4; ++e) { const float a0 = bflo(raw[ks][e]), a1 = bfhi(raw[ks][e]); ss += a0 * a0 + a1 * a1; } }
          ss += __shfl_xor(ss, 32);
          const float rq = rsqrtf(ss * (1.f / 64.f) + EPS);
#pragma unroll
          for (int ks = 0; ks < 4; ++ks) { v4u o; const f32x4 s0 = *(const LAS f32x4*)(qk + 16 * ks + 8 * hh), s1 = *(const LAS f32x4*)(qk + 16 * ks + 8 * hh + 4);
              o[0] = cvtpk(bflo(raw[ks][0]) * rq * s0[0], bfhi(raw[ks][0]) * rq * s0[1]); o[1] = cvtpk(bflo(raw[ks][1]) * rq * s0[2], bfhi(raw[ks][1]) * rq * s0[3]);
              o[2] = cvtpk(bflo(raw[ks][2]) * rq * s1[0], bfhi(raw[ks][2]) * rq * s1[1]); o[3] = cvtpk(bflo(raw[ks][3]) * rq * s1[2], bfhi(raw[ks][3]) * rq * s1[3]);
              qf[ks] = __builtin_bit_cast(bf16x8, o); } }
        f32x16 Sv[5];
#pragma unroll
        for (int kt = 0; kt < 5; ++kt) {
            if (kt >= kt_lo) {
                const LAS unsigned char* kp = lds + OFF_K + ((32 * (qi + kt) + r) * KS + 8 * hh) * 2;
                f32x16 a;
#pragma unroll
                for (int i = 0; i < 16; ++i) { const int cst = 128 - 32 * kt - (i & 3) - 8 * (i >> 2); a[i] = btl[32 + cst]; }
#pragma unroll
                for (int ks = 0; ks < 4; ++ks) a = MFMA32(*(const LAS bf16x8*)(kp + 32 * ks), qf[ks], a);
                Sv[kt] = a;
                if (kt == 2) __builtin_amdgcn_sched_barrier(0);
            } else {
#pragma unroll
                for (int i = 0; i < 16; ++i) Sv[kt][i] = NEG;
            }
        }
        float mx = sink;
#pragma unroll
        for (int kt = 0; kt < 5; ++kt)
#pragma unroll
            for (int i = 0; i < 16; ++i) mx = fmaxf(mx, Sv[kt][i]);
        mx = fmaxf(mx, __shfl_xor(mx, 32));
        float l = 0.f;
#pragma unroll
        for (int kt = 0; kt < 5; ++kt)
#pragma unroll
            for (int i = 0; i < 16; ++i) { const float p = __builtin_amdgcn_exp2f(Sv[kt][i] - mx); Sv[kt][i] = p; l += p; }
        l += __shfl_xor(l, 32);
        l += __builtin_amdgcn_exp2f(sink - mx);
        const float inv = 1.0f / l;
        { const bf16* qp = AQ + (size_t)(b * SEQ + t0 + 32 * (1 - qq) + r) * 1024 + h * 64 + 8 * hh;
#pragma unroll
          for (int ks = 0; ks < 4; ++ks) qraw[ks] = *(const v4u*)(qp + 16 * ks); }
        f32x16 O[2];
#pragma unroll
        for (int i = 0; i < 16; ++i) { O[0][i] = 0.f; O[1][i] = 0.f; }
#pragma unroll
        for (int kt = 0; kt < 5; ++kt) {
            if (kt >= kt_lo) {
#pragma unroll
                for (int s2 = 0; s2 < 2; ++s2) {
                    v4u pw;
#pragma unroll
                    for (int e = 0; e < 4; ++e) pw[e] = cvtpk(Sv[kt][8 * s2 + 2 * e], Sv[kt][8 * s2 + 2 * e + 1]);
                    const bf16x8 pb = __builtin_bit_cast(bf16x8, pw);
#pragma unroll
                    for (int dt = 0; dt < 2; ++dt) { const LAS unsigned char* vp = lds + OFF_V + ((32 * dt + r) * VS + 32 * (qi + kt) + 16 * s2 + 4 * hh) * 2;
                        const v2u lo = *(const LAS v2u*)(vp), hi = *(const LAS v2u*)(vp + 16);
                        const v4u va = (v4u){lo.x, lo.y, hi.x, hi.y};
                        O[dt] = MFMA32(__builtin_bit_cast(bf16x8, va), pb, O[dt]); }
                }
                if (kt & 1) __builtin_amdgcn_sched_barrier(0);
            }
        }
#pragma unroll
        for (int dt = 0; dt < 2; ++dt)
#pragma unroll
            for (int g4 = 0; g4 < 4; ++g4) { v2u wv; wv.x = cvtpk(O[dt][4 * g4] * inv, O[dt][4 * g4 + 1] * inv); wv.y = cvtpk(O[dt][4 * g4 + 2] * inv, O[dt][4 * g4 + 3] * inv);
                *(v2u*)((char*)OAT + pg8::blk_off(b * SEQ + t0 + r, h * 64 + 4 * hh + 32 * dt + 8 * g4, ATW / 64)) = wv; }
    }
    __syncthreads();
}
}

__global__ void __launch_bounds__(NWAVES * 64, 2) hyb_fwd(Args args) {
    extern __shared__ __attribute__((aligned(16))) unsigned char lds_raw[];
    LAS unsigned char* lds = (LAS unsigned char*)lds_raw;
    volatile LAS unsigned* MISC = (volatile LAS unsigned*)(lds + MISC_OFF);
    const int tid = threadIdx.x, lane = tid & 63, wave = __builtin_amdgcn_readfirstlane(tid >> 6);
    const int G = gridDim.x; const int bx = blockIdx.x; const int vcu = (G % 8 == 0) ? (bx % 8) * (G / 8) + bx / 8 : bx;
    unsigned char* ws = args.ws;
    unsigned* ctl = (unsigned*)(ws + WS_CTL);
    for (int u = tid; u < (LDS_BYTES - LDSCTL_OFF) / 4; u += NWAVES * 64) ((LAS unsigned*)(lds + LDSCTL_OFF))[u] = 0u;
    __syncthreads();
    XcdBarrier bar; bar.bar = ctl + CW_BAR + args.li * XCD_BAR_WORDS; bar.x = 0; bar.st = nullptr;
    if (MK_N_LAUNCHES != N_PHASES) bar = xcd_barrier_post(ctl + CW_BAR + args.li * XCD_BAR_WORDS, MISC + 8);
#ifndef LOCAL_SEAMS
#define LOCAL_SEAMS 0x1fa
#endif
    unsigned* xcctab = ctl + CW_XCC + args.li * 256;
    if (MK_N_LAUNCHES != N_PHASES && tid == 0) __hip_atomic_store(xcctab + bx, xb_xcc_id() + 1u, __ATOMIC_RELAXED, __HIP_MEMORY_SCOPE_AGENT);
    int canon = -1;
#define GRID_BAR_FULL() do { if (MK_N_LAUNCHES != N_PHASES) { xcd_barrier(bar); \
        if (canon < 0) { if (wave == 0) { \
                unsigned me_[4]; for (int q_ = 0; q_ < 4; ++q_) me_[q_] = __hip_atomic_load(xcctab + lane + 64 * q_, __ATOMIC_RELAXED, __HIP_MEMORY_SCOPE_AGENT);     \
                const unsigned rep_ = __hip_atomic_load(xcctab + (lane & 7), __ATOMIC_RELAXED, __HIP_MEMORY_SCOPE_AGENT);                                             \
                bool ok = (G == 256) & (rep_ != 0u) & (me_[0] == rep_) & (me_[1] == rep_) & (me_[2] == rep_) & (me_[3] == rep_); \
                for (int o_ = 1; o_ < 8; ++o_) ok = ok & (rep_ != (unsigned)__shfl(rep_, (lane + o_) & 7));                                                          \
                ok = __all(ok); if (lane == 0) MISC[11] = ok ? 1u : 0u; } \
            __syncthreads(); canon = (int)MISC[11]; } } } while (0)
#define GRID_BAR(k) do { if (MK_N_LAUNCHES != N_PHASES) { if (((LOCAL_SEAMS >> (k)) & 1) && canon == 1) xcd_barrier_local(bar); else GRID_BAR_FULL(); } } while (0)
    const int lo = args.ph_lo, hi = args.ph_hi;
#ifndef PH_MASK
#define PH_MASK 0xfff
#endif
#ifndef P3_MASK
#define P3_MASK 3
#endif
#define IN(k) (((PH_MASK >> (k)) & 1) && lo <= (k) && (k) < hi)
#define BOTH(k) (IN(k) && IN((k) + 1))
#ifndef REP_MASK
#define REP_MASK 0
#endif
#define REP(k) for (int rep_ = 0; rep_ < (((REP_MASK >> (k)) & 1) ? 2 : 1); ++rep_)
#define SEAM(k) do { if (BOTH(k) || rep_ == 0 && ((REP_MASK >> (k)) & 1)) GRID_BAR(k); } while (0)
    const float* x = args.in[0]; const float* c = args.in[1]; const float* w_ada = args.in[2]; const float* b_ada = args.in[3];
    const float* norm1_g = args.in[4]; const float* norm2_g = args.in[5]; const float* w_in = args.in[6]; const float* lb_logits = args.in[7];
    const float* hg_out_g = args.in[8]; const float* q_norm_g = args.in[9]; const float* k_norm_g = args.in[10]; const float* sinks = args.in[11];
    const float* rel_bias = args.in[12]; const float* w_bh = args.in[13]; const float* w_ba = args.in[14]; const float* w_out = args.in[15];
    const float* w_ff1 = args.in[16]; const float* w_ff2 = args.in[17];
    float* out = args.out;
    float* ADA = (float*)(ws + WS_ADA); float* LB = (float*)(ws + WS_LB); float* BT = (float*)(ws + WS_BT);
    bf16* WIN = (bf16*)(ws + WS_WIN); bf16* WBH = (bf16*)(ws + WS_WBH); bf16* WBA = (bf16*)(ws + WS_WBA); bf16* WOUT = (bf16*)(ws + WS_WOUT); bf16* WFF1 = (bf16*)(ws + WS_WFF1); bf16* WFF2 = (bf16*)(ws + WS_WFF2);
    unsigned char* ar = ws + WS_ARENA;
    bf16* QH = (bf16*)(ar + AO_QH); float* LOGF = (float*)(ar + AO_LOGF); bf16* VH = (bf16*)(ar + AO_VH); bf16* GH = (bf16*)(ar + AO_GH);
    bf16* AQ = (bf16*)(ar + AO_AQ); bf16* AK = (bf16*)(ar + AO_AK); bf16* VT = (bf16*)(ar + AO_VT); bf16* GSCR = (bf16*)(ar + AO_GSCR);
    bf16* MERGED = (bf16*)(ar + AO_MERGED); bf16* HB = (bf16*)(ar + AO_H); bf16* XN2 = (bf16*)(ar + AO_XN2); bf16* D1 = (bf16*)(ar + AO_D1);
    bf16* XN = (bf16*)(ar + AO_XN); bf16* OHG = (bf16*)out; bf16* OAT = (bf16*)((char*)out + 4 * MiB); bf16* QC = (bf16*)((char*)out + 8 * MiB); bf16* OLOC = (bf16*)((char*)out + 12 * MiB);
    float* SLOC = (float*)(ar + AO_SLOC); float* BSEG = (float*)(ar + AO_BSEG);
    const int gw = vcu * NWAVES + wave, NGW = G * NWAVES;

    if (IN(0)) REP(0) {
        if (bx < 192) p0_ada(lds, c, w_ada, b_ada, ADA, bx, tid);
        else if (bx == 192) {
            for (int i = tid; i < 1024; i += 512) { const float l0 = lb_logits[i], l1 = lb_logits[1024 + i]; LB[i] = 1.0f / (1.0f + expf(l1 - l0)); }
            for (int i = tid; i < 16 * 128; i += 512) { const int h = i >> 7, n = i & 127;
                int bkt = n; if (n >= 16) { bkt = 16 + (int)(logf((float)n / 16.0f) / logf(8.0f) * 16.0f); bkt = bkt > 31 ? 31 : bkt; }
                BT[i] = rel_bias[bkt * 16 + h]; }
        }
        LAS float* scr = (LAS float*)(lds + wave * P0_SCR);
        constexpr int I_IN = (DM / 64) * (INW / 64);
        const DescWin dw{w_in, WIN};
        if (bx < 192) transpose_items(dw, (bx * NWAVES + wave) * 2, 1, (bx * NWAVES + wave) * 2 + 2, scr, lane);
        else transpose_items(dw, 3072 + (bx - 192) * NWAVES + wave, 512, I_IN, scr, lane);
        SEAM(0);
    }
    if (IN(1)) REP(1) {
        norm_rows<false>(x, nullptr, norm1_g, ADA + 0 * DM, ADA + 1 * DM, lay::boff(XN, (size_t)(bx & 7) * lay::X8), bx, wave, lane);
        SEAM(1);
    }
    if (IN(2)) REP(2) {
        pg8::Gemm g{XN, XN, WIN, WIN, DM, lay::X8, lay::X8}; pg8::StaticOrder S; S.init(M, INW - 2 * DM, G, bx, P2_WGM, true);
        pg8::EpiProj E{QH, VH, GH, AQ, AK, VT, GSCR, GSCR, LOGF, LB};
        pg8::gemm_phase<pg8::EpiProj, pg8::StaticOrder, GEMM_ALIGN, GEMM_SP2>(lds + RING_OFF, g, S, E);
        if (bx >= 128) {
            LAS float* scr = (LAS float*)(lds + wave * P0_SCR);
            const DescRest dr{w_bh, w_ba, w_out, w_ff1, w_ff2, WBH, WBA, WOUT, WFF1, WFF2};
            transpose_items(dr, (bx - 128) * NWAVES + wave, 128 * NWAVES, DescRest::NITEMS, scr, lane);
        }
        SEAM(2);
    }
    const int xb = bx & 7, xi = bx >> 3;
    if (IN(3)) REP(3) {
        const size_t xbs = (size_t)xb;
        hg::hgrn_seg(lds, xb * 8 + (xi >> 2), xi & 3, lay::boff(QH, xbs * lay::X4), lay::boff(LOGF, xbs * lay::X8), lay::boff(VH, xbs * lay::X4), lay::boff(OLOC, xbs * lay::D4), lay::boff(QC, xbs * lay::D4), lay::boff(SLOC, xbs * lay::X2), lay::boff(BSEG, xbs * lay::XB));
        const bool split3 = BOTH(3) && REP_MASK == 0 && MK_N_LAUNCHES != N_PHASES && ((LOCAL_SEAMS >> 3) & 1) && canon == 1;
        unsigned tok3 = ~0u;
        if (split3) tok3 = xcd_barrier_local_arrive(bar);
        { LAS float* bt = (LAS float*)(lds + at::OFF_BT);
          static_assert(16 * at::BTS == 6 * 512, "bias table fill");
          float btv[6];
#pragma unroll
          for (int k = 0; k < 6; ++k) { const int i = tid + 512 * k, hd = i / at::BTS, e = i % at::BTS - 32; btv[k] = BT[hd * 128 + (e < 0 ? 0 : (e > 127 ? 127 : e))]; }
#pragma unroll
          for (int k = 0; k < 6; ++k) { const int i = tid + 512 * k, e = i % at::BTS - 32; bt[i] = (e >= 0 && e < 128) ? btv[k] * at::L2E : at::NEG; }
          if (tid < 64) ((LAS float*)(lds + at::OFF_QK))[tid] = q_norm_g[tid] * k_norm_g[tid] * (0.125f * at::L2E); }
        for (int e = 0; e < 2; ++e) at::attn_unit(lds, xb * 64 + xi * 2 + e, lay::boff(AQ, xbs * lay::X4), lay::boff(AK, xbs * lay::X1), lay::boff(VT, xbs * lay::X1), lay::boff(OAT, xbs * lay::D4), q_norm_g, k_norm_g, sinks);
        if (split3) xcd_barrier_local_wait(bar, tok3); else SEAM(3);
    }
    if (IN(4)) REP(4) {
        const size_t xbs = (size_t)xb;
        hg::hgrn_fix(lds, xb * 8 + (xi >> 2), xi & 3, lay::boff(OLOC, xbs * lay::D4), lay::boff(QC, xbs * lay::D4), lay::boff(SLOC, xbs * lay::X2), lay::boff(BSEG, xbs * lay::XB), lay::boff(GH, xbs * lay::X4), hg_out_g, lay::boff(OHG, xbs * lay::D4));
        SEAM(4);
    }
    if (IN(5)) REP(5) {
        pg8::Gemm4 g{XN, OHG, OAT, WIN + (size_t)22 * 256 * DM, WIN + (size_t)30 * 256 * DM, WBH, WBA, DM, HGW, lay::X8, lay::D4, lay::D4};
        pg8::QuadOrder S; S.b.init(M, DM, G, bx, P56_WGM);
        pg8::EpiMerge4 E{lay::boff(GSCR, (size_t)xb * lay::AR + (size_t)xi * 262144), MERGED};
        pg8::gemm_phase<pg8::EpiMerge4, pg8::QuadOrder, GEMM_ALIGN, GEMM_SP2, true, true, pg8::Gemm4>(lds + RING_OFF, g, S, E);
        SEAM(5);
    }
    if (IN(6)) REP(6) {
        pg8::Gemm g{MERGED, MERGED, WOUT, WOUT, DM, lay::X8, lay::X8}; pg8::StaticOrder S; S.init(M, DM, G, bx, P56_WGM);
        pg8::EpiDelta E{D1, ADA + 2 * DM, 12288};
        pg8::gemm_phase<pg8::EpiDelta, pg8::StaticOrder, GEMM_ALIGN, GEMM_SP2>(lds + RING_OFF, g, S, E);
        SEAM(6);
    }
    if (IN(7)) REP(7) {
        norm_rows<true>(x, lay::boff(D1, (size_t)(bx & 7) * lay::X8), norm2_g, ADA + 3 * DM, ADA + 4 * DM, lay::boff(XN2, (size_t)(bx & 7) * lay::X8), bx, wave, lane);
        SEAM(7);
    }
    if (IN(8)) REP(8) {
        pg8::Gemm g{XN2, XN2, WFF1, WFF1, DM, lay::X8, lay::X8}; pg8::StaticOrder S; S.init(M, DFF, G, bx, P8_WGM);
        pg8::EpiRelu2 E{HB, DFF};
        pg8::gemm_phase<pg8::EpiRelu2, pg8::StaticOrder, GEMM_ALIGN, GEMM_SP2>(lds + RING_OFF, g, S, E);
        SEAM(8);
    }
    if (IN(9)) {
        pg8::Gemm g{HB, HB, WFF2, WFF2, DFF, lay::X32, lay::X32}; pg8::StaticOrder S; S.init(M, DM, G, bx, P9_WGM);
        pg8::EpiResGate E{x, D1, out, ADA + 5 * DM, 12288};
        pg8::gemm_phase<pg8::EpiResGate, pg8::StaticOrder, GEMM_ALIGN, GEMM_SP2>(lds + RING_OFF, g, S, E);
    }
#undef IN
#undef BOTH
#undef GRID_BAR
#undef GRID_BAR_FULL
}

extern "C" void kernel_launch(void* const* d_in, const int* in_sizes, int n_in, void* d_out, int out_size, void* d_ws, size_t ws_size, hipStream_t stream) {
    static int grid = 0;
    if (grid == 0) {
        if (n_in != 18 || out_size != M * DM || ws_size < WS_END) { fprintf(stderr, "kernel_launch: unexpected shapes (n_in %d, out %d, ws %zu)\n", n_in, out_size, ws_size); grid = -1; return; }
        int dev = 0, cus = 0, per_cu = 0;
        if (hipGetDevice(&dev) != hipSuccess || hipDeviceGetAttribute(&cus, hipDeviceAttributeMultiprocessorCount, dev) != hipSuccess) { grid = -1; return; }
        if (hipFuncSetAttribute((const void*)hyb_fwd, hipFuncAttributeMaxDynamicSharedMemorySize, LDS_BYTES) != hipSuccess) { fprintf(stderr, "kernel_launch: hipFuncSetAttribute failed\n"); grid = -1; return; }
        if (hipOccupancyMaxActiveBlocksPerMultiprocessor(&per_cu, (const void*)hyb_fwd, NWAVES * 64, LDS_BYTES) != hipSuccess || per_cu < 1) { fprintf(stderr, "kernel_launch: occupancy query says %d\n", per_cu); per_cu = 1; }
        (void)hipGetLastError();
        if (cus < 256) { fprintf(stderr, "kernel_launch: %d CUs: this kernel needs 256 co-resident workgroups (one per CU); nothing launched\n", cus); grid = -1; return; }
        grid = 256;
    }
    if (grid < 0) return;
    (void)hipMemsetAsync((char*)d_ws + WS_CTL, 0, CTL_ZERO_BYTES, stream);
    Args a{};
    for (int i = 0; i < 18; ++i) a.in[i] = (const float*)d_in[i];
    a.out = (float*)d_out; a.ws = (unsigned char*)d_ws;
#ifndef PROBE_PHASE
#define PROBE_PHASE -1
#endif
    if (PROBE_PHASE >= 0) {
        a.ph_lo = 0; a.ph_hi = PROBE_PHASE + 1; a.li = 0;
        hipLaunchKernelGGL(hyb_fwd, dim3(grid), dim3(NWAVES * 64), LDS_BYTES, stream, a);
        a.ph_lo = PROBE_PHASE; a.ph_hi = N_PHASES; a.li = 1;
        hipLaunchKernelGGL(hyb_fwd, dim3(grid), dim3(NWAVES * 64), LDS_BYTES, stream, a);
    } else if (MK_N_LAUNCHES == 1) {
        a.ph_lo = 0; a.ph_hi = N_PHASES; a.li = 0;
        hipLaunchKernelGGL(hyb_fwd, dim3(grid), dim3(NWAVES * 64), LDS_BYTES, stream, a);
    } else {
        for (int li = 0; li < N_PHASES; ++li) { a.ph_lo = li; a.ph_hi = li + 1; a.li = 0;
            hipLaunchKernelGGL(hyb_fwd, dim3(grid), dim3(NWAVES * 64), LDS_BYTES, stream, a); }
    }
}
```

Baseline: 1.772 ms.

## Pipeline loads across phases, transpose V via LDS, split barriers around norm

Several independent changes are bundled. The V^T epilogue now transposes through LDS using ds_read_tr16 so it writes 16-byte vectors instead of scattered 2-byte stores. The merge epilogue, the adaLN weight GEMV and the norm_rows loops get double-buffered register prefetch. The bias-table fill moves into attn_unit, the GEMM prologue issues more stages before it waits, and the barrier after the output projection is split so the x loads in the second norm overlap the wait. The barrier spin conditions are also changed to counter-based checks, which adds correctness risk alongside the extra register pressure.

Measured after the change: 1.761 ms (median of 3 runs). About the same (-0.6%).

```diff
diff --git a/kernel.hip b/kernel.hip
--- a/kernel.hip
+++ b/kernel.hip
@@ -89,7 +89,7 @@
 
 struct EpiProj {
     static constexpr bool PERM = true;
-    bf16_t *QH, *VH, *GH, *AQ, *AK, *VT, *GHG, *GAT; float* LOGF; const float* lb;
+    bf16_t *QH, *VH, *GH, *AQ, *AK, *VT, *GHG, *GAT; float* LOGF; const float* lb; PG8_LAS unsigned char* tsc;
     __device__ __forceinline__ bool operator()(const f32x4 (&acc)[2][2][4][2], const Unit& u, int wr, int wc, int fr, int fq) const {
         const int pn = u.pn; const int row0 = u.pm * BM + wr * 64 + fr; const int cin = wc * 32 + 8 * fq;
         const size_t bb = (size_t)(u.pm >> 3);
@@ -121,16 +121,26 @@
             return false;
         }
         if (mode == 4) {
+            typedef short v4i16_t __attribute__((ext_vector_type(4)));
+            PG8_LAS unsigned char* sc = tsc + (wr * 4 + wc) * 1024;
+            PG8_LAS unsigned char* wp = sc + fr * 64 + fq * 16;
+            PG8_LAS unsigned char* rp = sc + (8 * (fq & 1) + (fr >> 2)) * 64 + (16 * (fq >> 1) + 4 * (fr & 3)) * 2;
 #pragma unroll
             for (int ai = 0; ai < 2; ++ai)
 #pragma unroll
-                for (int m = 0; m < 4; ++m) { const int row = row0 + ai * HALF + m * 16; const int b = row >> 11, t = row & 2047;
-#pragma unroll
-                    for (int bj = 0; bj < 2; ++bj) { const f32x4 v0 = acc[ai][bj][m][0], v1 = acc[ai][bj][m][1]; const int c = col0 + bj * HALF;
-                        bf16_t* p = base + ((size_t)(b * 256 + c)) * 2048 + t;
-                        const unsigned w0 = cvtpk(v0[0], v0[1]), w1 = cvtpk(v0[2], v0[3]), w2 = cvtpk(v1[0], v1[1]), w3 = cvtpk(v1[2], v1[3]);
-                        p[0] = (bf16_t)w0; p[2048] = (bf16_t)(w0 >> 16); p[2 * 2048] = (bf16_t)w1; p[3 * 2048] = (bf16_t)(w1 >> 16);
-                        p[4 * 2048] = (bf16_t)w2; p[5 * 2048] = (bf16_t)(w2 >> 16); p[6 * 2048] = (bf16_t)w3; p[7 * 2048] = (bf16_t)(w3 >> 16); } }
+                for (int m = 0; m < 4; ++m) { const int trow = u.pm * BM + wr * 64 + ai * HALF + m * 16 + 8 * (fq & 1); const int b = trow >> 11, t = trow & 2047;
+#pragma unroll
+                    for (int bj = 0; bj < 2; ++bj) { const f32x4 v0 = acc[ai][bj][m][0], v1 = acc[ai][bj][m][1];
+                        u32x4 w; w.x = cvtpk(v0[0], v0[1]); w.y = cvtpk(v0[2], v0[3]); w.z = cvtpk(v1[0], v1[1]); w.w = cvtpk(v1[2], v1[3]);
+                        *(PG8_LAS u32x4*)wp = w;
+                        asm volatile("" ::: "memory");
+                        const v4i16_t ta = __builtin_amdgcn_ds_read_tr16_b64_v4i16((PG8_LAS v4i16_t*)rp), tb = __builtin_amdgcn_ds_read_tr16_b64_v4i16((PG8_LAS v4i16_t*)(rp + 256));
+                        asm volatile("" ::: "memory");
+                        const int c = bj * HALF + wc * 32 + 16 * (fq >> 1) + fr;
+                        typedef unsigned u32x2_t __attribute__((ext_vector_type(2)));
+                        const u32x2_t xa = __builtin_bit_cast(u32x2_t, ta), xb = __builtin_bit_cast(u32x2_t, tb);
+                        u32x4 o; o.x = xa.x; o.y = xa.y; o.z = xb.x; o.w = xb.y;
+                        *(u32x4*)(base + ((size_t)(b * 256 + c)) * 2048 + t) = o; } }
             return false;
         }
 #pragma unroll
@@ -243,25 +253,31 @@
             return false;
         }
         if (u.seg == 2) {
-#pragma unroll
-            for (int ai = 0; ai < 2; ++ai) {
-                u32x4 gh[4][2], ga[4][2];
-#pragma unroll
-                for (int m = 0; m < 4; ++m)
-#pragma unroll
-                    for (int bj = 0; bj < 2; ++bj) { const int pc = ((ai * 4 + m) * 2 + bj) * 512; gh[m][bj] = sc[pc]; ga[m][bj] = sc[8192 + pc]; }
-#pragma unroll
-                for (int m = 0; m < 4; ++m)
-#pragma unroll
-                    for (int bj = 0; bj < 2; ++bj) { const u32x4 h = gh[m][bj], a = ga[m][bj];
+            u32x4 gh[2][2][2], ga[2][2][2];
+            auto ldq = [&](int q, int sb) __attribute__((always_inline)) {
+#pragma unroll
+                for (int mm = 0; mm < 2; ++mm)
+#pragma unroll
+                    for (int bj = 0; bj < 2; ++bj) { const int pc = (((q >> 1) * 4 + (q & 1) * 2 + mm) * 2 + bj) * 512; gh[sb][mm][bj] = sc[pc]; ga[sb][mm][bj] = sc[8192 + pc]; } };
+            ldq(0, 0);
+#pragma unroll
+            for (int q = 0; q < 4; ++q) { const int sb = q & 1, ai = q >> 1;
+                if (q + 1 < 4) ldq(q + 1, sb ^ 1);
+                __builtin_amdgcn_sched_barrier(0);
+#pragma unroll
+                for (int mm = 0; mm < 2; ++mm)
+#pragma unroll
+                    for (int bj = 0; bj < 2; ++bj) { const int m = (q & 1) * 2 + mm; const u32x4 h = gh[sb][mm][bj], a = ga[sb][mm][bj];
                         f32x4 r0, r1;
                         r0[0] = bflo(h.x) * __builtin_amdgcn_rcpf(bflo(a.x)); r0[1] = bfhi(h.x) * __builtin_amdgcn_rcpf(bfhi(a.x));
                         r0[2] = bflo(h.y) * __builtin_amdgcn_rcpf(bflo(a.y)); r0[3] = bfhi(h.y) * __builtin_amdgcn_rcpf(bfhi(a.y));
                         r1[0] = bflo(h.z) * __builtin_amdgcn_rcpf(bflo(a.z)); r1[1] = bfhi(h.z) * __builtin_amdgcn_rcpf(bfhi(a.z));
                         r1[2] = bflo(h.w) * __builtin_amdgcn_rcpf(bflo(a.w)); r1[3] = bfhi(h.w) * __builtin_amdgcn_rcpf(bfhi(a.w));
                         acc[ai][bj][m][0] *= r0; acc[ai][bj][m][1] *= r1; }
-                asm volatile("" : "+v"(acc[ai][0][0][0]), "+v"(acc[ai][0][0][1]), "+v"(acc[ai][0][1][0]), "+v"(acc[ai][0][1][1]), "+v"(acc[ai][0][2][0]), "+v"(acc[ai][0][2][1]), "+v"(acc[ai][0][3][0]), "+v"(acc[ai][0][3][1]),
-                                  "+v"(acc[ai][1][0][0]), "+v"(acc[ai][1][0][1]), "+v"(acc[ai][1][1][0]), "+v"(acc[ai][1][1][1]), "+v"(acc[ai][1][2][0]), "+v"(acc[ai][1][2][1]), "+v"(acc[ai][1][3][0]), "+v"(acc[ai][1][3][1]) :: "memory");
+                { const int m0 = (q & 1) * 2;
+                  asm volatile("" : "+v"(acc[ai][0][m0][0]), "+v"(acc[ai][0][m0][1]), "+v"(acc[ai][0][m0 + 1][0]), "+v"(acc[ai][0][m0 + 1][1]),
+                                    "+v"(acc[ai][1][m0][0]), "+v"(acc[ai][1][m0][1]), "+v"(acc[ai][1][m0 + 1][0]), "+v"(acc[ai][1][m0 + 1][1]) :: "memory"); }
+                __builtin_amdgcn_sched_barrier(0);
             }
             return true;
         }
@@ -371,10 +387,9 @@
     cA = g.a(0, cur.pm) + (size_t)cur.pm * (2 * hstep); cB = g.b(0) + (size_t)cur.pn * (2 * hstep);
     if constexpr (SP2) {
         PG8_STAGE(PG8_SB(0, 0), cB, voffB); PG8_STAGE(PG8_SB(0, 1), cB + hstep, voffB); PG8_STAGE(PG8_SA(0, 0), cA, voffA); PG8_STAGE(PG8_SA(0, 1), cA + hstep, voffA);
+        PG8_STAGE(PG8_SB(1, 0), cB + kstepB, voffB); PG8_STAGE(PG8_SA(1, 0), cA + kstep, voffA); PG8_STAGE(PG8_SB(1, 1), cB + hstep + kstepB, voffB);
         if (wr == 1) PG8_BAR;
-        PG8_WAIT_V(2); PG8_BAR;
-        PG8_STAGE(PG8_SB(1, 0), cB + kstepB, voffB); PG8_STAGE(PG8_SA(1, 0), cA + kstep, voffA); PG8_STAGE(PG8_SB(1, 1), cB + hstep + kstepB, voffB);
-        PG8_WAIT_V(6); PG8_BAR;
+        PG8_WAIT_V(6); PG8_BAR; PG8_BAR;
     } else {
         PG8_STAGE(PG8_SB(0, 0), cB, voffB); PG8_STAGE(PG8_SA(0, 0), cA, voffA); PG8_STAGE(PG8_SB(0, 1), cB + hstep, voffB); PG8_STAGE(PG8_SA(0, 1), cA + hstep, voffA);
         if (wr == 1) PG8_BAR;
@@ -487,6 +502,8 @@
 constexpr int LDSCTL_OFF = 8 * P0_SCR, MISC_OFF = LDSCTL_OFF + 320;
 static_assert(LDSCTL_OFF >= RING_BYTES, "lds map");
 constexpr int LDS_BYTES = 147456;
+constexpr int VT_TSC_OFF = 134144;
+static_assert(VT_TSC_OFF >= MISC_OFF + 256 && VT_TSC_OFF + 8192 <= LDS_BYTES, "V^T scratch");
 
 #define GAS __attribute__((address_space(1)))
 #define LAS __attribute__((address_space(3)))
@@ -555,7 +572,7 @@
             xb_add(&bar[XB_XGEN(b.x)], 1u);
             asm volatile("s_waitcnt vmcnt(0)" ::: "memory");
         } else {
-            XB_SPIN(xb_ld(&bar[XB_XGEN(b.x)]) == gen, bar);
+            XB_SPIN(xb_ld(&bar[XB_XGEN(b.x)]) <= gen, bar);
             __builtin_amdgcn_fence(__ATOMIC_ACQUIRE, "agent");
             asm volatile("s_waitcnt vmcnt(0)" ::: "memory");
         }
@@ -574,7 +591,7 @@
         const unsigned old = xb_add(&bar[XB_XSUB(b.x)], 1u);
         const unsigned gen = old / nloc;
         if (old + 1u == (gen + 1u) * nloc) xb_add(&bar[XB_XGEN(b.x)], 1u);
-        else XB_SPIN(xb_ld(&bar[XB_XGEN(b.x)]) == gen, bar);
+        else XB_SPIN(xb_ld(&bar[XB_XSUB(b.x)]) < (gen + 1u) * nloc, bar);
         __builtin_amdgcn_fence(__ATOMIC_ACQUIRE, "agent");
         asm volatile("s_waitcnt vmcnt(0)" ::: "memory");
     }
@@ -599,7 +616,7 @@
 __device__ __forceinline__ void xcd_barrier_local_wait(const XcdBarrier& b, unsigned tok) {
     if (threadIdx.x == 0) {
         unsigned* bar = b.bar;
-        if (tok != ~0u) XB_SPIN(xb_ld(&bar[XB_XGEN(b.x)]) == tok, bar);
+        if (tok != ~0u) { const unsigned nloc = b.st[0]; XB_SPIN(xb_ld(&bar[XB_XSUB(b.x)]) < (tok + 1u) * nloc, bar); }
         __builtin_amdgcn_fence(__ATOMIC_ACQUIRE, "agent");
         asm volatile("s_waitcnt vmcnt(0)" ::: "memory");
     }
@@ -664,20 +681,34 @@
 __device__ __forceinline__ void p0_ada(LAS unsigned char* lds, const float* c, const float* w_ada, const float* b_ada, float* ada, int blk, int tid) {
     LAS float* cact = (LAS float*)lds;
     LAS float* red = (LAS float*)(lds + 65536);
-    for (int i = tid; i < 8 * 2048; i += 512) { const int b = i >> 11, k = i & 2047; const float x = c[i]; cact[k * 8 + b] = x * pg8::sigmoidf_(x); }
+    { float cv[32];
+#pragma unroll
+      for (int q = 0; q < 32; ++q) cv[q] = c[tid + 512 * q];
+#pragma unroll
+      for (int q = 0; q < 32; ++q) { const int i = tid + 512 * q, b = i >> 11, k = i & 2047; const float x = cv[q]; cact[k * 8 + b] = x * pg8::sigmoidf_(x); } }
     __syncthreads();
     const int cq = tid & 15, kg = tid >> 4;
     f32x4 acc[8];
 #pragma unroll
     for (int b = 0; b < 8; ++b) acc[b] = (f32x4){0.f, 0.f, 0.f, 0.f};
     const float* wp = w_ada + (size_t)kg * 12288 + 64 * blk + 4 * cq;
-#pragma unroll 8
-    for (int i = 0; i < 64; ++i) {
-        const f32x4 w = __builtin_nontemporal_load((const f32x4*)(wp + (size_t)i * 32 * 12288));
-        const int k = kg + 32 * i;
-        const f32x4 c0 = *(const LAS f32x4*)(cact + k * 8), c1 = *(const LAS f32x4*)(cact + k * 8 + 4);
-        acc[0] += w * c0[0]; acc[1] += w * c0[1]; acc[2] += w * c0[2]; acc[3] += w * c0[3];
-        acc[4] += w * c1[0]; acc[5] += w * c1[1]; acc[6] += w * c1[2]; acc[7] += w * c1[3];
+    const float bias_v = b_ada[64 * blk + (tid & 63)];
+    f32x4 wb[2][8];
+#pragma unroll
+    for (int q = 0; q < 8; ++q) wb[0][q] = __builtin_nontemporal_load((const f32x4*)(wp + (size_t)q * 32 * 12288));
+#pragma unroll
+    for (int bt = 0; bt < 8; ++bt) {
+        if (bt + 1 < 8) {
+#pragma unroll
+            for (int q = 0; q < 8; ++q) wb[(bt + 1) & 1][q] = __builtin_nontemporal_load((const f32x4*)(wp + (size_t)((bt + 1) * 8 + q) * 32 * 12288)); }
+        __builtin_amdgcn_sched_barrier(0);
+#pragma unroll
+        for (int q = 0; q < 8; ++q) { const f32x4 w = wb[bt & 1][q];
+            const int k = kg + 32 * (bt * 8 + q);
+            const f32x4 c0 = *(const LAS f32x4*)(cact + k * 8), c1 = *(const LAS f32x4*)(cact + k * 8 + 4);
+            acc[0] += w * c0[0]; acc[1] += w * c0[1]; acc[2] += w * c0[2]; acc[3] += w * c0[3];
+            acc[4] += w * c1[0]; acc[5] += w * c1[1]; acc[6] += w * c1[2]; acc[7] += w * c1[3]; }
+        __builtin_amdgcn_sched_barrier(0);
     }
 #pragma unroll
     for (int b = 0; b < 8; ++b) *(LAS f32x4*)(red + (kg * 8 + b) * 64 + 4 * cq) = acc[b];
@@ -685,47 +716,62 @@
     { const int b = tid >> 6, col = tid & 63; float s = 0.f;
 #pragma unroll 8
       for (int g = 0; g < 32; ++g) s += red[(g * 8 + b) * 64 + col];
-      ada[b * 12288 + 64 * blk + col] = s + b_ada[64 * blk + col]; }
-    __syncthreads();
-}
-
-template <bool DELTA>
-__device__ __forceinline__ void norm_rows(const float* src, const bf16* delta, const float* g, const float* shift, const float* scale, bf16* dst, int bx, int wave, int lane) {
+      ada[b * 12288 + 64 * blk + col] = s + bias_v; }
+    __syncthreads();
+}
+
+namespace pg8n { struct NoHookN { __device__ __forceinline__ void operator()() const {} }; }
+template <bool DELTA, class Hook>
+__device__ __forceinline__ void norm_rows(LAS unsigned char* lds, const float* src, const bf16* delta, const float* g, const float* shift, const float* scale, bf16* dst, int bx, int wave, int lane, const Hook hook) {
     const int b = bx & 7, r0 = (bx >> 3) * NWAVES + wave;
     const float* shb = shift + b * 12288; const float* scb = scale + b * 12288;
-    constexpr bool HOIST = !DELTA;
-    f32x4 gm[8], shv[8];
-    if constexpr (HOIST) {
-#pragma unroll
-    for (int j = 0; j < 8; ++j) { const int col = 4 * lane + 256 * j; gm[j] = *(const f32x4*)(g + col) * (*(const f32x4*)(scb + col) + 1.0f); shv[j] = *(const f32x4*)(shb + col); } }
-    for (int k = 0; k < 8; k += 2) {
+    f32x4 xv[2][2][8]; v2u ev[2][2][8];
+#define NR_LOADX(S, K) do { const int m0_ = b * SEQ + r0 + 256 * (K), m1_ = m0_ + 256; \
+        const GAS f32x4* x0_ = (const GAS f32x4*)(src + (size_t)m0_ * DM) + lane; const GAS f32x4* x1_ = (const GAS f32x4*)(src + (size_t)m1_ * DM) + lane; \
+        _Pragma("unroll") for (int j = 0; j < 8; ++j) { xv[S][0][j] = __builtin_nontemporal_load(&x0_[64 * j]); xv[S][1][j] = __builtin_nontemporal_load(&x1_[64 * j]); } } while (0)
+#define NR_LOADD(S, K) do { if (DELTA) { const int m0_ = b * SEQ + r0 + 256 * (K), m1_ = m0_ + 256; \
+            const GAS v2u* d0_ = (const GAS v2u*)(delta + (size_t)m0_ * DM) + lane; const GAS v2u* d1_ = (const GAS v2u*)(delta + (size_t)m1_ * DM) + lane; \
+            _Pragma("unroll") for (int j = 0; j < 8; ++j) { ev[S][0][j] = d0_[64 * j]; ev[S][1][j] = d1_[64 * j]; } } } while (0)
+#define NR_LOAD(S, K) do { NR_LOADX(S, K); NR_LOADD(S, K); } while (0)
+    NR_LOADX(0, 0);
+    { const int col = 4 * (wave * 64 + lane);
+      const f32x4 tg = *(const f32x4*)(g + col), tsc = *(const f32x4*)(scb + col), tsh = *(const f32x4*)(shb + col);
+      __builtin_amdgcn_sched_barrier(0);
+      hook();
+      NR_LOADD(0, 0);
+      __builtin_amdgcn_sched_barrier(0);
+      *(LAS f32x4*)(lds + col * 4) = tg * (tsc + 1.0f); *(LAS f32x4*)(lds + 8192 + col * 4) = tsh; }
+    __syncthreads();
+    auto step = [&](auto kc) __attribute__((always_inline)) {
+        constexpr int k = decltype(kc)::value, s = (k >> 1) & 1;
         const int m0 = b * SEQ + r0 + 256 * k, m1 = m0 + 256;
-        const GAS f32x4* x0 = (const GAS f32x4*)(src + (size_t)m0 * DM) + lane; const GAS f32x4* x1 = (const GAS f32x4*)(src + (size_t)m1 * DM) + lane;
-        f32x4 v0[8], v1[8];
-#pragma unroll
-        for (int j = 0; j < 8; ++j) { v0[j] = __builtin_nontemporal_load(&x0[64 * j]); v1[j] = __builtin_nontemporal_load(&x1[64 * j]); }
+        unsigned zo = 0; asm volatile("" : "+v"(zo));
         if (DELTA) {
-            const GAS v2u* d0 = (const GAS v2u*)(delta + (size_t)m0 * DM) + lane; const GAS v2u* d1 = (const GAS v2u*)(delta + (size_t)m1 * DM) + lane;
-            v2u e0[8], e1[8];
-#pragma unroll
-            for (int j = 0; j < 8; ++j) { e0[j] = d0[64 * j]; e1[j] = d1[64 * j]; }
-#pragma unroll
-            for (int j = 0; j < 8; ++j) { v0[j].x += bflo(e0[j].x); v0[j].y += bfhi(e0[j].x); v0[j].z += bflo(e0[j].y); v0[j].w += bfhi(e0[j].y);
-                                          v1[j].x += bflo(e1[j].x); v1[j].y += bfhi(e1[j].x); v1[j].z += bflo(e1[j].y); v1[j].w += bfhi(e1[j].y); }
-        }
+#pragma unroll
+            for (int j = 0; j < 8; ++j) {
+#pragma unroll
+                for (int q = 0; q < 2; ++q) { xv[s][q][j].x += bflo(ev[s][q][j].x); xv[s][q][j].y += bfhi(ev[s][q][j].x); xv[s][q][j].z += bflo(ev[s][q][j].y); xv[s][q][j].w += bfhi(ev[s][q][j].y); } }
+        }
+        if constexpr (k + 2 < 8) NR_LOAD(1 - s, k + 2);
+        __builtin_amdgcn_sched_barrier(0);
         float s0 = 0.f, s1 = 0.f;
 #pragma unroll
-        for (int j = 0; j < 8; ++j) { s0 += (v0[j].x * v0[j].x + v0[j].y * v0[j].y) + (v0[j].z * v0[j].z + v0[j].w * v0[j].w); s1 += (v1[j].x * v1[j].x + v1[j].y * v1[j].y) + (v1[j].z * v1[j].z + v1[j].w * v1[j].w); }
+        for (int j = 0; j < 8; ++j) { const f32x4 p = xv[s][0][j], q = xv[s][1][j]; s0 += (p.x * p.x + p.y * p.y) + (p.z * p.z + p.w * p.w); s1 += (q.x * q.x + q.y * q.y) + (q.z * q.z + q.w * q.w); }
         const float ra = rsqrtf(wave_sum(s0) * (1.f / DM) + EPS), rb = rsqrtf(wave_sum(s1) * (1.f / DM) + EPS);
-        GAS unsigned char* o0 = (GAS unsigned char*)dst + ((size_t)(m0 >> 7) * (DM / 64)) * 16384; GAS unsigned char* o1 = (GAS unsigned char*)dst + ((size_t)(m1 >> 7) * (DM / 64)) * 16384;
+        GAS unsigned char* o0 = (GAS unsigned char*)dst + zo + ((size_t)(m0 >> 7) * (DM / 64)) * 16384; GAS unsigned char* o1 = (GAS unsigned char*)dst + zo + ((size_t)(m1 >> 7) * (DM / 64)) * 16384;
 #pragma unroll
         for (int j = 0; j < 8; ++j) { const int col = 4 * lane + 256 * j;
-            f32x4 gmj, shj;
-            if constexpr (HOIST) { gmj = gm[j]; shj = shv[j]; } else { gmj = *(const f32x4*)(g + col) * (*(const f32x4*)(scb + col) + 1.0f); shj = *(const f32x4*)(shb + col); }
-            const f32x4 ya = (v0[j] * ra) * gmj + shj, yb = (v1[j] * rb) * gmj + shj;
+            const f32x4 gmj = *(const LAS f32x4*)(lds + zo + col * 4), shj = *(const LAS f32x4*)(lds + zo + 8192 + col * 4);
+            const f32x4 ya = (xv[s][0][j] * ra) * gmj + shj, yb = (xv[s][1][j] * rb) * gmj + shj;
             v2u wa, wb; wa.x = cvtpk(ya.x, ya.y); wa.y = cvtpk(ya.z, ya.w); wb.x = cvtpk(yb.x, yb.y); wb.y = cvtpk(yb.z, yb.w);
-            *(GAS v2u*)(o0 + (size_t)(col >> 6) * 16384 + pg8::lds_byte(m0 & 127, col & 63)) = wa; *(GAS v2u*)(o1 + (size_t)(col >> 6) * 16384 + pg8::lds_byte(m1 & 127, col & 63)) = wb; }
-    }
+            *(GAS v2u*)(o0 + (size_t)(col >> 6) * 16384 + pg8::lds_byte(m0 & 127, col & 63)) = wa; *(GAS v2u*)(o1 + (size_t)(col >> 6) * 16384 + pg8::lds_byte(m1 & 127, col & 63)) = wb;
+            if (j & 1) __builtin_amdgcn_sched_barrier(0); }
+    };
+    step(std::integral_constant<int, 0>{}); step(std::integral_constant<int, 2>{}); step(std::integral_constant<int, 4>{}); step(std::integral_constant<int, 6>{});
+#undef NR_LOAD
+#undef NR_LOADX
+#undef NR_LOADD
+    __syncthreads();
 }
 
 namespace hg {
@@ -785,7 +831,7 @@
                     const int t = 8 * w + i + e;
                     *(LAS unsigned*)(lds + OFF_QT + (t * QS + d0) * 2) = cvtpk(q0, q1);
                     *(LAS unsigned*)(lds + OFF_KT + (t * QS + d0) * 2) = cvtpk(kt[e][0], kt[e][1]);
-                    *(unsigned*)(qcp + (size_t)(i + e) * 1024) = cvtpk(q0 * X0, q1 * X1);
+                    if (j > 0) *(unsigned*)(qcp + (size_t)(i + e) * 1024) = cvtpk(q0 * X0, q1 * X1);
                 }
                 kA[i >> 1] = cvtpk(kt[0][0], kt[1][0]); kB[i >> 1] = cvtpk(kt[0][1], kt[1][1]);
                 vA[i >> 1] = (vv[i] & 0xffffu) | (vv[i + 1] << 16); vB[i >> 1] = (vv[i] >> 16) | (vv[i + 1] & 0xffff0000u);
@@ -854,16 +900,34 @@
     const int l15 = lane & 15, lq = lane >> 4;
     const size_t colh = (size_t)h * 128;
     const size_t rowb = (size_t)b * SEQ + (size_t)j * 512;
+    f32x4 gg[8];
+#pragma unroll
+    for (int vt = 0; vt < 8; ++vt) gg[vt] = *(const f32x4*)(gout + 16 * vt + 4 * lq);
+    v2u olA[8], gtA[8]; bf16x8 qbA[4];
+    { const size_t rb_ = (rowb + 64 * w + l15) * 1024 + colh;
+#pragma unroll
+      for (int vt = 0; vt < 8; ++vt) { olA[vt] = *(const v2u*)(OLOC + rb_ + 16 * vt + 4 * lq); gtA[vt] = *(const v2u*)(GH + rb_ + 16 * vt + 4 * lq); }
+      if (j > 0) {
+#pragma unroll
+          for (int ks = 0; ks < 4; ++ks) qbA[ks] = *(const bf16x8*)(QC + rb_ + 32 * ks + 8 * lq); } }
     if (j > 0) {
         const int v = tid >> 2, dq = 32 * (tid & 3);
-        f32x4 a[8];
+        f32x4 a[8], bsv[8], slv[8];
         { const float* sp = SLOC + ((size_t)(bh * 4) * 128 + v) * 128 + dq;
 #pragma unroll
           for (int i = 0; i < 8; ++i) a[i] = *(const f32x4*)(sp + 4 * i); }
+        if (j > 1) {
+            const float* sp = SLOC + ((size_t)(bh * 4 + 1) * 128 + v) * 128 + dq; const float* bp = BSEG + (size_t)(bh * 4 + 1) * 128 + dq;
+#pragma unroll
+            for (int i = 0; i < 8; ++i) { bsv[i] = *(const f32x4*)(bp + 4 * i); slv[i] = *(const f32x4*)(sp + 4 * i); }
+        }
+        __builtin_amdgcn_sched_barrier(0);
         for (int sg = 1; sg < j; ++sg) {
-            const float* sp = SLOC + ((size_t)(bh * 4 + sg) * 128 + v) * 128 + dq; const float* bp = BSEG + (size_t)(bh * 4 + sg) * 128 + dq;
-#pragma unroll
-            for (int i = 0; i < 8; ++i) { const f32x4 bs = *(const f32x4*)(bp + 4 * i), sl = *(const f32x4*)(sp + 4 * i);
+            if (sg > 1) { const float* sp = SLOC + ((size_t)(bh * 4 + sg) * 128 + v) * 128 + dq; const float* bp = BSEG + (size_t)(bh * 4 + sg) * 128 + dq;
+#pragma unroll
+                for (int i = 0; i < 8; ++i) { bsv[i] = *(const f32x4*)(bp + 4 * i); slv[i] = *(const f32x4*)(sp + 4 * i); } }
+#pragma unroll
+            for (int i = 0; i < 8; ++i) { const f32x4 bs = bsv[i], sl = slv[i];
                 a[i][0] = a[i][0] * fast_exp(bs[0]) + sl[0]; a[i][1] = a[i][1] * fast_exp(bs[1]) + sl[1]; a[i][2] = a[i][2] * fast_exp(bs[2]) + sl[2]; a[i][3] = a[i][3] * fast_exp(bs[3]) + sl[3]; }
         }
 #pragma unroll
@@ -871,9 +935,6 @@
             *(LAS v4u*)(lds + OFF_SI + (v * QS + dq + 4 * i) * 2) = wv; }
     }
     __syncthreads();
-    f32x4 gg[8];
-#pragma unroll
-    for (int vt = 0; vt < 8; ++vt) gg[vt] = *(const f32x4*)(gout + 16 * vt + 4 * lq);
 #define FIX_LOAD(I4, OL, GT, QB) do { const size_t rb_ = (rowb + 64 * w + 16 * (I4) + l15) * 1024 + colh; \
         _Pragma("unroll") for (int vt = 0; vt < 8; ++vt) { OL[vt] = *(const v2u*)(OLOC + rb_ + 16 * vt + 4 * lq); GT[vt] = *(const v2u*)(GH + rb_ + 16 * vt + 4 * lq); } \
         if (j > 0) { _Pragma("unroll") for (int ks = 0; ks < 4; ++ks) QB[ks] = *(const bf16x8*)(QC + rb_ + 32 * ks + 8 * lq); } } while (0)
@@ -890,8 +951,8 @@
             wv.x = cvtpk(o[vt][0] * r * gg[vt][0] * bflo(GT[vt].x), o[vt][1] * r * gg[vt][1] * bfhi(GT[vt].x)); \
             wv.y = cvtpk(o[vt][2] * r * gg[vt][2] * bflo(GT[vt].y), o[vt][3] * r * gg[vt][3] * bfhi(GT[vt].y)); \
             *(v2u*)((char*)OHG + pg8::blk_off((int)(rowb + t), (int)colh + 16 * vt + 4 * lq, HGW / 64)) = wv; } } while (0)
-    { v2u olA[8], gtA[8], olB[8], gtB[8]; bf16x8 qbA[4], qbB[4];
-      FIX_LOAD(0, olA, gtA, qbA); FIX_LOAD(1, olB, gtB, qbB);
+    { v2u olB[8], gtB[8]; bf16x8 qbB[4];
+      FIX_LOAD(1, olB, gtB, qbB);
       FIX_PROC(0, olA, gtA, qbA); FIX_LOAD(2, olA, gtA, qbA);
       FIX_PROC(1, olB, gtB, qbB); FIX_LOAD(3, olB, gtB, qbB);
       FIX_PROC(2, olA, gtA, qbA);
@@ -910,7 +971,7 @@
 constexpr int KS = 72, VS = 264;
 constexpr int OFF_K = 0, OFF_V = 256 * KS * 2  , OFF_BT = OFF_V + 64 * VS * 2  , BTS = 192, OFF_QK = OFF_BT + 16 * BTS * 4, LDS_END = OFF_QK + 256;
 static_assert(LDS_END <= RING_BYTES, "attn lds");
-__device__ __forceinline__ void attn_unit(LAS unsigned char* lds, int unit, const bf16* AQ, const bf16* AK, const bf16* VT, bf16* OAT, const float* qg, const float* kg, const float* sinks) {
+__device__ __forceinline__ void attn_unit(LAS unsigned char* lds, int unit, const bf16* AQ, const bf16* AK, const bf16* VT, bf16* OAT, const float* qg, const float* kg, const float* sinks, const float* BT) {
     const int tid = threadIdx.x, lane = tid & 63, r = lane & 31, hh = lane >> 5, w = __builtin_amdgcn_readfirstlane(tid >> 6);
     const int nq = unit & 15, kvh = (unit >> 4) & 3, b = unit >> 6;
     const int kbase = 128 * (nq - 1);
@@ -928,6 +989,17 @@
 #pragma unroll
       for (int p = 0; p < 4; ++p) { const int d = 16 * p + (tid >> 5); const int tk = (kbase + 8 * cv) < 0 ? 0 : (kbase + 8 * cv);
           vraw[p] = *(const v4u*)(VT + (size_t)((b * 4 + kvh) * 64 + d) * SEQ + tk); }
+      if (BT != nullptr) {
+          static_assert(16 * BTS == 6 * 512, "bias table fill");
+          LAS float* bt = (LAS float*)(lds + OFF_BT);
+          float btv[6];
+#pragma unroll
+          for (int k = 0; k < 6; ++k) { const int i = tid + 512 * k, hd = i / BTS, e = i % BTS - 32; btv[k] = BT[hd * 128 + (e < 0 ? 0 : (e > 127 ? 127 : e))]; }
+          const float qkv = qg[tid & 63] * kg[tid & 63];
+#pragma unroll
+          for (int k = 0; k < 6; ++k) { const int i = tid + 512 * k, e = i % BTS - 32; bt[i] = (e >= 0 && e < 128) ? btv[k] * L2E : NEG; }
+          if (tid < 64) ((LAS float*)(lds + OFF_QK))[tid] = qkv * (0.125f * L2E);
+      }
       __builtin_amdgcn_sched_barrier(0);
 #pragma unroll
       for (int p = 0; p < 4; ++p) { const int key = 64 * p + (tid >> 3); const v4u raw = kraw[p];
@@ -1087,13 +1159,21 @@
     float* SLOC = (float*)(ar + AO_SLOC); float* BSEG = (float*)(ar + AO_BSEG);
     const int gw = vcu * NWAVES + wave, NGW = G * NWAVES;
 
+    bool split6 = false; unsigned tok6 = ~0u;
     if (IN(0)) REP(0) {
         if (bx < 192) p0_ada(lds, c, w_ada, b_ada, ADA, bx, tid);
         else if (bx == 192) {
-            for (int i = tid; i < 1024; i += 512) { const float l0 = lb_logits[i], l1 = lb_logits[1024 + i]; LB[i] = 1.0f / (1.0f + expf(l1 - l0)); }
-            for (int i = tid; i < 16 * 128; i += 512) { const int h = i >> 7, n = i & 127;
+            float l0v[2], l1v[2], rbv[4];
+#pragma unroll
+            for (int q = 0; q < 2; ++q) { const int i = tid + 512 * q; l0v[q] = lb_logits[i]; l1v[q] = lb_logits[1024 + i]; }
+#pragma unroll
+            for (int q = 0; q < 4; ++q) { const int i = tid + 512 * q, h = i >> 7, n = i & 127;
                 int bkt = n; if (n >= 16) { bkt = 16 + (int)(logf((float)n / 16.0f) / logf(8.0f) * 16.0f); bkt = bkt > 31 ? 31 : bkt; }
-                BT[i] = rel_bias[bkt * 16 + h]; }
+                rbv[q] = rel_bias[bkt * 16 + h]; }
+#pragma unroll
+            for (int q = 0; q < 2; ++q) LB[tid + 512 * q] = 1.0f / (1.0f + expf(l1v[q] - l0v[q]));
+#pragma unroll
+            for (int q = 0; q < 4; ++q) BT[tid + 512 * q] = rbv[q];
         }
         LAS float* scr = (LAS float*)(lds + wave * P0_SCR);
         constexpr int I_IN = (DM / 64) * (INW / 64);
@@ -1103,12 +1183,12 @@
         SEAM(0);
     }
     if (IN(1)) REP(1) {
-        norm_rows<false>(x, nullptr, norm1_g, ADA + 0 * DM, ADA + 1 * DM, lay::boff(XN, (size_t)(bx & 7) * lay::X8), bx, wave, lane);
+        norm_rows<false>(lds, x, (const bf16*)nullptr, norm1_g, ADA + 0 * DM, ADA + 1 * DM, lay::boff(XN, (size_t)(bx & 7) * lay::X8), bx, wave, lane, pg8n::NoHookN());
         SEAM(1);
     }
     if (IN(2)) REP(2) {
         pg8::Gemm g{XN, XN, WIN, WIN, DM, lay::X8, lay::X8}; pg8::StaticOrder S; S.init(M, INW - 2 * DM, G, bx, P2_WGM, true);
-        pg8::EpiProj E{QH, VH, GH, AQ, AK, VT, GSCR, GSCR, LOGF, LB};
+        pg8::EpiProj E{QH, VH, GH, AQ, AK, VT, GSCR, GSCR, LOGF, LB, lds + VT_TSC_OFF};
         pg8::gemm_phase<pg8::EpiProj, pg8::StaticOrder, GEMM_ALIGN, GEMM_SP2>(lds + RING_OFF, g, S, E);
         if (bx >= 128) {
             LAS float* scr = (LAS float*)(lds + wave * P0_SCR);
@@ -1124,15 +1204,7 @@
         const bool split3 = BOTH(3) && REP_MASK == 0 && MK_N_LAUNCHES != N_PHASES && ((LOCAL_SEAMS >> 3) & 1) && canon == 1;
         unsigned tok3 = ~0u;
         if (split3) tok3 = xcd_barrier_local_arrive(bar);
-        { LAS float* bt = (LAS float*)(lds + at::OFF_BT);
-          static_assert(16 * at::BTS == 6 * 512, "bias table fill");
-          float btv[6];
-#pragma unroll
-          for (int k = 0; k < 6; ++k) { const int i = tid + 512 * k, hd = i / at::BTS, e = i % at::BTS - 32; btv[k] = BT[hd * 128 + (e < 0 ? 0 : (e > 127 ? 127 : e))]; }
-#pragma unroll
-          for (int k = 0; k < 6; ++k) { const int i = tid + 512 * k, e = i % at::BTS - 32; bt[i] = (e >= 0 && e < 128) ? btv[k] * at::L2E : at::NEG; }
-          if (tid < 64) ((LAS float*)(lds + at::OFF_QK))[tid] = q_norm_g[tid] * k_norm_g[tid] * (0.125f * at::L2E); }
-        for (int e = 0; e < 2; ++e) at::attn_unit(lds, xb * 64 + xi * 2 + e, lay::boff(AQ, xbs * lay::X4), lay::boff(AK, xbs * lay::X1), lay::boff(VT, xbs * lay::X1), lay::boff(OAT, xbs * lay::D4), q_norm_g, k_norm_g, sinks);
+        for (int e = 0; e < 2; ++e) at::attn_unit(lds, xb * 64 + xi * 2 + e, lay::boff(AQ, xbs * lay::X4), lay::boff(AK, xbs * lay::X1), lay::boff(VT, xbs * lay::X1), lay::boff(OAT, xbs * lay::D4), q_norm_g, k_norm_g, sinks, e == 0 ? BT : nullptr);
         if (split3) xcd_barrier_local_wait(bar, tok3); else SEAM(3);
     }
     if (IN(4)) REP(4) {
@@ -1151,10 +1223,12 @@
         pg8::Gemm g{MERGED, MERGED, WOUT, WOUT, DM, lay::X8, lay::X8}; pg8::StaticOrder S; S.init(M, DM, G, bx, P56_WGM);
         pg8::EpiDelta E{D1, ADA + 2 * DM, 12288};
         pg8::gemm_phase<pg8::EpiDelta, pg8::StaticOrder, GEMM_ALIGN, GEMM_SP2>(lds + RING_OFF, g, S, E);
-        SEAM(6);
+        split6 = BOTH(6) && REP_MASK == 0 && MK_N_LAUNCHES != N_PHASES && ((LOCAL_SEAMS >> 6) & 1) && canon == 1;
+        if (split6) tok6 = xcd_barrier_local_arrive(bar); else SEAM(6);
     }
     if (IN(7)) REP(7) {
-        norm_rows<true>(x, lay::boff(D1, (size_t)(bx & 7) * lay::X8), norm2_g, ADA + 3 * DM, ADA + 4 * DM, lay::boff(XN2, (size_t)(bx & 7) * lay::X8), bx, wave, lane);
+        auto wait6 = [&]() __attribute__((always_inline)) { if (split6) xcd_barrier_local_wait(bar, tok6); };
+        norm_rows<true>(lds, x, lay::boff(D1, (size_t)(bx & 7) * lay::X8), norm2_g, ADA + 3 * DM, ADA + 4 * DM, lay::boff(XN2, (size_t)(bx & 7) * lay::X8), bx, wave, lane, wait6);
         SEAM(7);
     }
     if (IN(8)) REP(8) {
```
